# Kernel tuning notes

Hardware: AMD Instinct MI355X
Metric: run time of the kernel (lower is better)

Reference implementation:

```python
"""Hybrid parallel-branch backbone for a diffusion / flow-matching generator over latent tokens.

Inputs:  x (BATCH, SEQ, D_MODEL) noisy latent tokens on a grid of width GRID_W,
         c (BATCH, D_MODEL) conditioning vector, ctx (BATCH, CTX_LEN, D_MODEL) context tokens,
         c_ctx (D_MODEL,) learned constant conditioning for context tokens, plus per-layer weights
         stacked along a leading DEPTH axis.
Output:  latent stream (BATCH, SEQ, D_MODEL).

Each layer: adaLN-modulated pre-RMSNorm -> one combined input projection partitioned among
(A) short gated depthwise-conv mixer, (B) grouped-query attention with QK-norm and 2-D axial
rotary (latent queries see latent + context keys in one softmax), (C) chunked gMLP spatial gating,
plus three per-channel sigmoid branch gates; each branch projected to D_MODEL, gated sum, one
output projection, gated residual; then adaLN-modulated SwiGLU FFN with gated residual.
Context tokens run through the same weights (modulated by c_ctx) and only read context tokens.
"""
import jax, jax.numpy as jnp
from jax import lax

D_MODEL = 1024
BATCH = 2
SEQ = 8192
DEPTH = 4

GRID_W = 64
CTX_LEN = 256
HEAD_DIM = 64
N_Q_HEADS = 8
N_KV_HEADS = 2
GROUP = N_Q_HEADS // N_KV_HEADS
ATTN_WIDTH = N_Q_HEADS * HEAD_DIM
KV_WIDTH = N_KV_HEADS * HEAD_DIM
AXIS_DIM = HEAD_DIM // 2
ROPE_THETA = 10000.0
Q_BLOCK = 128
CONV_WIDTH = D_MODEL // 4
CONV_K = 3
CHUNK = 128
SG_GROUPS = 4
SG_WIDTH = D_MODEL // 4
N_BRANCH = 3
D_FF = -(-8 * D_MODEL // (3 * 256)) * 256
N_MOD = 6
EPS = 1e-6

OFF_Q = 3 * CONV_WIDTH
OFF_K = OFF_Q + ATTN_WIDTH
OFF_V = OFF_K + KV_WIDTH
OFF_U = OFF_V + KV_WIDTH
OFF_SV = OFF_U + SG_WIDTH
OFF_G = OFF_SV + SG_WIDTH
IN_WIDTH = OFF_G + N_BRANCH * D_MODEL


def rms_norm(x, g):
    xf = x.astype(jnp.float32)
    y = xf * lax.rsqrt(jnp.mean(xf * xf, axis=-1, keepdims=True) + EPS)
    return (y * g.astype(jnp.float32)).astype(x.dtype)


def modulate(h, shift, scale):
    return h * (1 + scale) + shift


def adaln(cond, w_mod, b_mod):
    return jnp.split(jax.nn.silu(cond) @ w_mod + b_mod, N_MOD, axis=-1)


def axial_rope_tables(n):
    rows = n // GRID_W
    row = jnp.repeat(jnp.arange(rows, dtype=jnp.float32), GRID_W)
    col = jnp.tile(jnp.arange(GRID_W, dtype=jnp.float32), rows)
    inv_freq = ROPE_THETA ** (-jnp.arange(0, AXIS_DIM, 2, dtype=jnp.float32) / AXIS_DIM)
    ang = jnp.stack([row[:, None] * inv_freq, col[:, None] * inv_freq], axis=1)
    return jnp.cos(ang), jnp.sin(ang)


def apply_rope(x, cos, sin):
    xr = x.astype(jnp.float32).reshape(*x.shape[:-1], 2, 2, AXIS_DIM // 2)
    x1, x2 = xr[..., 0, :], xr[..., 1, :]
    cs, sn = cos[:, None], sin[:, None]
    out = jnp.stack([x1 * cs - x2 * sn, x2 * cs + x1 * sn], axis=-2)
    return out.reshape(x.shape).astype(x.dtype)


def short_conv(z, w):
    zp = jnp.pad(z, ((0, 0), (1, 1), (0, 0)))
    return zp[:, :-2] * w[0] + zp[:, 1:-1] * w[1] + zp[:, 2:] * w[2]


def spatial_gate(u, v, sg_norm, w_s, b_s):
    v = rms_norm(v, sg_norm)
    B, S, _ = v.shape
    vc = v.reshape(B, S // CHUNK, CHUNK, SG_GROUPS, SG_WIDTH // SG_GROUPS)
    mixed = jnp.einsum('gts,bcsgd->bctgd', w_s, vc) + b_s.T[None, None, :, :, None]
    return u * mixed.reshape(B, S, SG_WIDTH)


def gqa_attend(q, k, v):
    s = jnp.einsum('bqhgd,bkhd->bhgqk', q, k).astype(jnp.float32) * (HEAD_DIM ** -0.5)
    p = jax.nn.softmax(s, axis=-1).astype(v.dtype)
    return jnp.einsum('bhgqk,bkhd->bqhgd', p, v)


def attend_blocks(q, k, v):
    B, S = q.shape[:2]
    nb = S // Q_BLOCK
    qb = jnp.moveaxis(q.reshape(B, nb, Q_BLOCK, N_KV_HEADS, GROUP, HEAD_DIM), 1, 0)
    out = lax.map(lambda qi: gqa_attend(qi, k, v), qb)
    return jnp.moveaxis(out, 0, 1).reshape(B, S, ATTN_WIDTH)


def project(h, w_in, q_gain, k_gain):
    p = h @ w_in
    a_b, a_c, a_x, q, k, v, u, sv, g = jnp.split(
        p, (CONV_WIDTH, 2 * CONV_WIDTH, OFF_Q, OFF_K, OFF_V, OFF_U, OFF_SV, OFF_G), axis=-1)
    q = rms_norm(q.reshape(*q.shape[:-1], N_Q_HEADS, HEAD_DIM), q_gain)
    k = rms_norm(k.reshape(*k.shape[:-1], N_KV_HEADS, HEAD_DIM), k_gain)
    v = v.reshape(*v.shape[:-1], N_KV_HEADS, HEAD_DIM)
    return a_b, a_c, a_x, q, k, v, u, sv, g


def project_kv(h, w_in, k_gain):
    k, v = jnp.split(h @ w_in[:, OFF_K:OFF_U], 2, axis=-1)
    k = rms_norm(k.reshape(*k.shape[:-1], N_KV_HEADS, HEAD_DIM), k_gain)
    return k, v.reshape(*v.shape[:-1], N_KV_HEADS, HEAD_DIM)


def merge_branches(a_b, a_c, a_x, attn, u, sv, g, conv_w, sg_norm, w_s, b_s, w_a, w_b, w_c, w_o):
    y_a = (a_b * short_conv(a_c * a_x, conv_w)) @ w_a
    y_b = attn @ w_b
    y_c = spatial_gate(jax.nn.gelu(u), jax.nn.gelu(sv), sg_norm, w_s, b_s) @ w_c
    g_a, g_b, g_c = jnp.split(jax.nn.sigmoid(g), N_BRANCH, axis=-1)
    return (g_a * y_a + g_b * y_b + g_c * y_c) @ w_o


def swiglu(h, w1, w3, w2):
    return (jax.nn.silu(h @ w1) * (h @ w3)) @ w2


def setup_inputs(seed: int = 0) -> dict:
    key = jax.random.key(seed)
    ks = jax.random.split(key, 24)
    f = jnp.float32
    D = D_MODEL

    def nrm(k, shape, scale):
        return jax.random.normal(k, shape, f) * scale

    return {
        'x': nrm(ks[0], (BATCH, SEQ, D), 1.0),
        'c': nrm(ks[1], (BATCH, D), 1.0),
        'ctx': nrm(ks[2], (BATCH, CTX_LEN, D), 1.0),
        'c_ctx': nrm(ks[3], (D,), 1.0),
        'w_mod': nrm(ks[4], (DEPTH, D, N_MOD * D), 0.5 * D ** -0.5),
        'b_mod': nrm(ks[5], (DEPTH, N_MOD * D), 0.02),
        'norm1': 1.0 + nrm(ks[6], (DEPTH, D), 0.02),
        'w_in': nrm(ks[7], (DEPTH, D, IN_WIDTH), D ** -0.5),
        'q_gain': 1.0 + nrm(ks[8], (DEPTH, HEAD_DIM), 0.02),
        'k_gain': 1.0 + nrm(ks[9], (DEPTH, HEAD_DIM), 0.02),
        'conv_w': nrm(ks[10], (DEPTH, CONV_K, CONV_WIDTH), CONV_K ** -0.5),
        'sg_norm': 1.0 + nrm(ks[11], (DEPTH, SG_WIDTH), 0.02),
        'w_s': nrm(ks[12], (DEPTH, SG_GROUPS, CHUNK, CHUNK), CHUNK ** -0.5),
        'b_s': 1.0 + nrm(ks[13], (DEPTH, SG_GROUPS, CHUNK), 0.02),
        'w_a': nrm(ks[14], (DEPTH, CONV_WIDTH, D), CONV_WIDTH ** -0.5),
        'w_b': nrm(ks[15], (DEPTH, ATTN_WIDTH, D), ATTN_WIDTH ** -0.5),
        'w_c': nrm(ks[16], (DEPTH, SG_WIDTH, D), SG_WIDTH ** -0.5),
        'w_o': nrm(ks[17], (DEPTH, D, D), D ** -0.5),
        'norm2': 1.0 + nrm(ks[18], (DEPTH, D), 0.02),
        'w_ff1': nrm(ks[19], (DEPTH, D, D_FF), D ** -0.5),
        'w_ff3': nrm(ks[20], (DEPTH, D, D_FF), D ** -0.5),
        'w_ff2': nrm(ks[21], (DEPTH, D_FF, D), D_FF ** -0.5),
    }


def reference(x, c, ctx, c_ctx, w_mod, b_mod, norm1, w_in, q_gain, k_gain, conv_w, sg_norm,
              w_s, b_s, w_a, w_b, w_c, w_o, norm2, w_ff1, w_ff3, w_ff2):
    n = x.shape[1]
    cos, sin = axial_rope_tables(n)
    B, L = ctx.shape[:2]
    for l in range(DEPTH):
        last = l == DEPTH - 1
        sh1, sc1, gt1, sh2, sc2, gt2 = [m[:, None, :] for m in adaln(c, w_mod[l], b_mod[l])]
        csh1, csc1, cgt1, csh2, csc2, cgt2 = adaln(c_ctx, w_mod[l], b_mod[l])

        h_ctx = modulate(rms_norm(ctx, norm1[l]), csh1, csc1)
        if last:
            k_c, v_c = project_kv(h_ctx, w_in[l], k_gain[l])
        else:
            ca_b, ca_c, ca_x, q_c, k_c, v_c, cu, csv, cg = project(h_ctx, w_in[l], q_gain[l], k_gain[l])
            attn_c = gqa_attend(q_c.reshape(B, L, N_KV_HEADS, GROUP, HEAD_DIM), k_c, v_c)
            attn_c = attn_c.reshape(B, L, ATTN_WIDTH)

        h = modulate(rms_norm(x, norm1[l]), sh1, sc1)
        a_b, a_c, a_x, q, k, v, u, sv, g = project(h, w_in[l], q_gain[l], k_gain[l])
        q = apply_rope(q, cos, sin)
        k = apply_rope(k, cos, sin)
        k_all = jnp.concatenate([k, k_c], axis=1)
        v_all = jnp.concatenate([v, v_c], axis=1)
        attn = attend_blocks(q, k_all, v_all)
        x = x + gt1 * merge_branches(a_b, a_c, a_x, attn, u, sv, g, conv_w[l], sg_norm[l],
                                     w_s[l], b_s[l], w_a[l], w_b[l], w_c[l], w_o[l])
        x = x + gt2 * swiglu(modulate(rms_norm(x, norm2[l]), sh2, sc2), w_ff1[l], w_ff3[l], w_ff2[l])

        if not last:
            ctx = ctx + cgt1 * merge_branches(ca_b, ca_c, ca_x, attn_c, cu, csv, cg, conv_w[l],
                                              sg_norm[l], w_s[l], b_s[l], w_a[l], w_b[l],
                                              w_c[l], w_o[l])
            ctx = ctx + cgt2 * swiglu(modulate(rms_norm(ctx, norm2[l]), csh2, csc2),
                                      w_ff1[l], w_ff3[l], w_ff2[l])
    return x
```

## Files before the change

### kernel.hip

```cpp
#include <hip/hip_runtime.h>
#include <hip/hip_cooperative_groups.h>
#include <hip/hip_bf16.h>
#include <cstdio>
#include <cstdint>
#include <cmath>
namespace cg = cooperative_groups;
namespace pg8 {
#define PG8_LAS __attribute__((address_space(3)))
typedef unsigned short bf16_t;
typedef short bf16x8 __attribute__((ext_vector_type(8)));
typedef float f32x4 __attribute__((ext_vector_type(4)));
typedef unsigned u32x4 __attribute__((ext_vector_type(4)));
constexpr int BM = 256, BK = 64, HALF = 128, HTB = HALF * BK * 2  , STAGE_BYTES = 8 * HTB, NXCD = 8, WGM = 8;

__host__ __device__ __forceinline__ int lds_byte(int r, int c) { const int st = (r >> 4) * 2 + (c >> 5), rr = r & 15, cc = c & 31, ob = rr * 64 + cc * 2; return st * 1024 + (ob ^ (((ob >> 9) & 1) << 5)); }
__host__ __device__ __forceinline__ void stage_rc(int b, int& R, int& C) { const int st = b / 1024, sb = b % 1024, swz = sb ^ (((sb >> 9) & 1) << 5); R = (st >> 1) * 16 + swz / 64; C = (st & 1) * 32 + (swz % 64) / 2; }
__host__ __device__ __forceinline__ int perm32(int rho) { const int n = rho >> 4, i = rho & 15; return 8 * (i >> 2) + 4 * n + (i & 3); }

struct Unit { int pm, pn; };
struct Gemm { const bf16_t* A; const bf16_t* Bt; int M, N, K; };

struct StaticOrder {
    int nM, nN, nwg, G, c;
    __host__ __device__ void init(int M, int N, int G_, int c_) { nM = M / BM; nN = N / BM; nwg = nM * nN; G = G_; c = c_; }
    __host__ __device__ bool next(int i, Unit& u) const {
        const long L = (long)i * G + c; if (L >= nwg) return false;
        int wgid = (int)L; { const int q = nwg / NXCD, r = nwg % NXCD, xcd = wgid % NXCD, off = wgid / NXCD; wgid = (xcd < r ? xcd * (q + 1) : r * (q + 1) + (xcd - r) * q) + off; }
        const int nig = WGM * nN, gid = wgid / nig, fm = gid * WGM, gsz = (nM - fm) < WGM ? (nM - fm) : WGM;
        u.pm = fm + ((wgid % nig) % gsz); u.pn = (wgid % nig) / gsz; return true;
    }
    __device__ __forceinline__ void a_ready(const Unit&) const {}
    __device__ __forceinline__ void done(const Unit&) const {}
};

__device__ __forceinline__ unsigned cvt_pk_bf16(float lo, float hi) { unsigned r; asm volatile("v_cvt_pk_bf16_f32 %0, %1, %2" : "=v"(r) : "v"(lo), "v"(hi)); return r; }
typedef float f32x2 __attribute__((ext_vector_type(2)));
__device__ __forceinline__ float bf_lo(unsigned w) { return __uint_as_float(w << 16); }
__device__ __forceinline__ float bf_hi(unsigned w) { return __uint_as_float(w & 0xffff0000u); }
__device__ __forceinline__ float sigmoid_f(float x) { return __builtin_amdgcn_rcpf(1.0f + __builtin_amdgcn_exp2f(-1.4426950408889634f * x)); }
__device__ __forceinline__ float gelu_tanh_f(float x) { const float in2 = 1.5957691216057308f * (x + 0.044715f * x * x * x); return x * sigmoid_f(in2); }
__device__ __forceinline__ f32x4 act4(f32x4 v, int act) {
    if (act == 1) return (f32x4){gelu_tanh_f(v[0]), gelu_tanh_f(v[1]), gelu_tanh_f(v[2]), gelu_tanh_f(v[3])};
    if (act == 2) return (f32x4){sigmoid_f(v[0]), sigmoid_f(v[1]), sigmoid_f(v[2]), sigmoid_f(v[3])};
    return v;
}
constexpr float ATT_C2 = 0.125f * 1.4426950408889634f;
typedef unsigned u32x2 __attribute__((ext_vector_type(2)));
struct EpiInProj {
    static constexpr bool PERM = true, AFTER_DRAIN = false;
    bf16_t *PCONV, *Q, *Kb, *Vb, *PSG, *PG; const float *qg, *kg, *cosT, *sinT;
    __device__ __forceinline__ void operator()(const f32x4 (&acc)[2][2][4][2], const Unit& u, int wr, int wc, int fr, int fq) const {
        const int row0 = u.pm * BM + wr * 64 + fr, pn = u.pn;
        if (pn >= 3 && pn < 6) {
            const bool isq = pn < 5, isv = (pn == 5) && (wc >= 2), latent = u.pm < 64;
            const float* gp = isq ? qg : kg;
            f32x4 gn[2][2];
#pragma unroll
            for (int bj = 0; bj < 2; ++bj)
#pragma unroll
                for (int n = 0; n < 2; ++n) gn[bj][n] = *(const f32x4*)(gp + 32 * bj + 16 * n + 4 * fq);
#pragma unroll
            for (int ai = 0; ai < 2; ++ai)
#pragma unroll
                for (int m = 0; m < 4; ++m) {
                    const int row = row0 + ai * HALF + m * 16;
                    f32x4 v[2][2];
#pragma unroll
                    for (int bj = 0; bj < 2; ++bj)
#pragma unroll
                        for (int n = 0; n < 2; ++n) v[bj][n] = acc[ai][bj][m][n];
                    if (!isv) {
                        float ss = 0.f;
#pragma unroll
                        for (int bj = 0; bj < 2; ++bj)
#pragma unroll
                            for (int n = 0; n < 2; ++n) { const f32x4 x = v[bj][n]; ss += (x[0] * x[0] + x[1] * x[1]) + (x[2] * x[2] + x[3] * x[3]); }
                        ss += __shfl_xor(ss, 16); ss += __shfl_xor(ss, 32);
                        const float r = (1.0f / sqrtf(ss * (1.0f / 64.0f) + 1e-6f)) * (isq ? ATT_C2 : 1.0f);
#pragma unroll
                        for (int bj = 0; bj < 2; ++bj)
#pragma unroll
                            for (int n = 0; n < 2; ++n) v[bj][n] = v[bj][n] * gn[bj][n] * r;
                        if (latent) {
                            const int t = row & 8191;
#pragma unroll
                            for (int bj = 0; bj < 2; ++bj) {
                                const f32x4 c = *(const f32x4*)(cosT + t * 32 + bj * 16 + 4 * fq), s = *(const f32x4*)(sinT + t * 32 + bj * 16 + 4 * fq);
                                const f32x4 x1 = v[bj][0], x2 = v[bj][1];
                                v[bj][0] = x1 * c - x2 * s; v[bj][1] = x2 * c + x1 * s;
                            }
                        }
                    }
                    bf16_t* dst;
                    if (isq) dst = Q + (size_t)row * 512 + (pn - 3) * 256 + wc * 64;
                    else {
                        const int rc = row - 16384;
                        const size_t kvrow = latent ? (size_t)((row >> 13) * 8448 + (row & 8191)) : (size_t)((rc >> 8) * 8448 + 8192 + (rc & 255));
                        dst = isv ? Vb + kvrow * 128 + (wc - 2) * 64 : Kb + kvrow * 128 + wc * 64;
                    }
#pragma unroll
                    for (int bj = 0; bj < 2; ++bj)
#pragma unroll
                        for (int n = 0; n < 2; ++n) { u32x2 w; w.x = cvt_pk_bf16(v[bj][n][0], v[bj][n][1]); w.y = cvt_pk_bf16(v[bj][n][2], v[bj][n][3]);
                            *(u32x2*)(dst + 32 * bj + 16 * n + 4 * fq) = w; }
                }
        } else {
            bf16_t* base; int ld, colt, act;
            if (pn < 3) { base = PCONV; ld = 768; colt = pn * 256; act = 0; }
            else if (pn < 8) { base = PSG; ld = 512; colt = (pn - 6) * 256; act = 1; }
            else { base = PG; ld = 3072; colt = (pn - 8) * 256; act = 2; }
            const int col0 = colt + wc * 32 + 8 * fq;
#pragma unroll
            for (int ai = 0; ai < 2; ++ai)
#pragma unroll
                for (int m = 0; m < 4; ++m) { bf16_t* rowp = base + (size_t)(row0 + ai * HALF + m * 16) * ld + col0;
#pragma unroll
                    for (int bj = 0; bj < 2; ++bj) { const f32x4 v0 = act4(acc[ai][bj][m][0], act), v1 = act4(acc[ai][bj][m][1], act);
                        u32x4 w; w.x = cvt_pk_bf16(v0[0], v0[1]); w.y = cvt_pk_bf16(v0[2], v0[3]); w.z = cvt_pk_bf16(v1[0], v1[1]); w.w = cvt_pk_bf16(v1[2], v1[3]);
                        *(u32x4*)(rowp + bj * HALF) = w; } }
        }
    }
};
template <int MODE> struct EpiMerge {
    static constexpr bool PERM = true, AFTER_DRAIN = false;
    const bf16_t* PG; int goff; float* zf; bf16_t* z;
    __device__ __forceinline__ void operator()(const f32x4 (&acc)[2][2][4][2], const Unit& u, int wr, int wc, int fr, int fq) const {
        const int row0 = u.pm * BM + wr * 64 + fr, col0 = u.pn * BM + wc * 32 + 8 * fq;
#pragma unroll
        for (int ai = 0; ai < 2; ++ai)
#pragma unroll
            for (int m = 0; m < 4; ++m) { const size_t row = (size_t)(row0 + ai * HALF + m * 16);
#pragma unroll
                for (int bj = 0; bj < 2; ++bj) { const int col = col0 + bj * HALF;
                    const u32x4 gw = *(const u32x4*)(PG + row * 3072 + goff + col);
                    f32x4 v0 = acc[ai][bj][m][0] * (f32x4){bf_lo(gw.x), bf_hi(gw.x), bf_lo(gw.y), bf_hi(gw.y)};
                    f32x4 v1 = acc[ai][bj][m][1] * (f32x4){bf_lo(gw.z), bf_hi(gw.z), bf_lo(gw.w), bf_hi(gw.w)};
                    float* zp = zf + row * 1024 + col;
                    if (MODE >= 1) { v0 = v0 + *(const f32x4*)zp; v1 = v1 + *(const f32x4*)(zp + 4); }
                    if (MODE <= 1) { *(f32x4*)zp = v0; *(f32x4*)(zp + 4) = v1; }
                    else { u32x4 w; w.x = cvt_pk_bf16(v0[0], v0[1]); w.y = cvt_pk_bf16(v0[2], v0[3]); w.z = cvt_pk_bf16(v1[0], v1[1]); w.w = cvt_pk_bf16(v1[2], v1[3]);
                        *(u32x4*)(z + row * 1024 + col) = w; } } }
    }
};
struct EpiResid {
    static constexpr bool PERM = false, AFTER_DRAIN = false;
    float* xlat; float* xctx; const float* modl; int gidx;
    __device__ __forceinline__ void operator()(const f32x4 (&acc)[2][2][4][2], const Unit& u, int wr, int wc, int fr, int fq) const {
        const int row0 = u.pm * BM + wr * 64 + fr, col0 = u.pn * BM + wc * 32 + 4 * fq;
        const bool latent = u.pm < 64; const int src = latent ? (u.pm >> 5) : 2;
        f32x4 gt[2][2];
#pragma unroll
        for (int bj = 0; bj < 2; ++bj)
#pragma unroll
            for (int n = 0; n < 2; ++n) gt[bj][n] = *(const f32x4*)(modl + src * 6144 + gidx * 1024 + col0 + bj * HALF + n * 16);
#pragma unroll
        for (int ai = 0; ai < 2; ++ai)
#pragma unroll
            for (int m = 0; m < 4; ++m) { const int row = row0 + ai * HALF + m * 16;
                float* xp = (latent ? xlat + (size_t)row * 1024 : xctx + (size_t)(row - 16384) * 1024) + col0;
#pragma unroll
                for (int bj = 0; bj < 2; ++bj)
#pragma unroll
                    for (int n = 0; n < 2; ++n) { float* p = xp + bj * HALF + n * 16; *(f32x4*)p = *(const f32x4*)p + gt[bj][n] * acc[ai][bj][m][n]; } }
    }
};
struct EpiSwiGLU {
    static constexpr bool PERM = true, AFTER_DRAIN = false;
    bf16_t* HFF;
    __device__ __forceinline__ void operator()(const f32x4 (&acc)[2][2][4][2], const Unit& u, int wr, int wc, int fr, int fq) const {
        const int row0 = u.pm * BM + wr * 64 + fr, col0 = u.pn * HALF + wc * 32 + 8 * fq;
#pragma unroll
        for (int ai = 0; ai < 2; ++ai)
#pragma unroll
            for (int m = 0; m < 4; ++m) { const size_t row = (size_t)(row0 + ai * HALF + m * 16);
                const f32x4 a0 = acc[ai][0][m][0], a1 = acc[ai][0][m][1], b0 = acc[ai][1][m][0], b1 = acc[ai][1][m][1];
                f32x4 h0, h1;
#pragma unroll
                for (int j = 0; j < 4; ++j) { h0[j] = a0[j] * sigmoid_f(a0[j]) * b0[j]; h1[j] = a1[j] * sigmoid_f(a1[j]) * b1[j]; }
                u32x4 w; w.x = cvt_pk_bf16(h0[0], h0[1]); w.y = cvt_pk_bf16(h0[2], h0[3]); w.z = cvt_pk_bf16(h1[0], h1[1]); w.w = cvt_pk_bf16(h1[2], h1[3]);
                *(u32x4*)(HFF + row * 2816 + col0) = w; }
    }
};
template <class Epi, class Sched, bool ALIGN_EPI = false, bool SP2 = false>
__device__ __forceinline__ void gemm_phase(PG8_LAS unsigned char* lds, const Gemm g, const Sched& S, const Epi& E) {
    int tid_ = threadIdx.x; asm volatile("" : "+v"(tid_)); const int tid = tid_, wid = __builtin_amdgcn_readfirstlane(tid >> 6), lane = tid & 63, wr = wid >> 2, wc = wid & 3, fr = lane & 15, fq = lane >> 4;
    int K_ = g.K; asm volatile("" : "+s"(K_)); const int K = K_, nt = K / BK;
    unsigned voffA[2], voffB[2];
#pragma unroll
    for (int i = 0; i < 2; ++i) { int R, C; stage_rc(tid * 16 + i * 8192, R, C); const int Rb = Epi::PERM ? ((R & ~31) + perm32(R & 31)) : R;
        voffA[i] = (unsigned)(R * K + C) * 2u; voffB[i] = (unsigned)(Rb * K + C) * 2u; }
    const size_t kstep = (size_t)(BK * 2);
    const size_t hstep = (size_t)HALF * K * 2;
    const size_t tstep = 2 * hstep;
    const unsigned ldsw = (unsigned)wid * 1024u;
    const int aoff = lds_byte(wr * 64 + fr, fq * 8), boff = lds_byte(wc * 32 + fr, fq * 8);
#define PG8_SA(b, h) (((b) * 2 + (h)) * HTB)
#define PG8_SB(b, h) ((4 + (b) * 2 + (h)) * HTB)
#define PG8_STAGE(bufoff, gbase, voff) do { _Pragma("unroll") for (int _i = 0; _i < 2; ++_i) \
        __builtin_amdgcn_global_load_lds((const unsigned*)((const char*)(gbase) + (voff)[_i]), (PG8_LAS unsigned*)(lds + (bufoff) + ldsw + _i * 8192), 16, 0, 0); } while (0)
#define PG8_LDA(dst, b, h) do { _Pragma("unroll") for (int m = 0; m < 4; ++m) _Pragma("unroll") for (int k = 0; k < 2; ++k) dst[m][k] = *(const PG8_LAS bf16x8*)(lds + PG8_SA(b, h) + aoff + m * 2048 + k * 1024); } while (0)
#define PG8_LDB(dst, b, h) do { _Pragma("unroll") for (int n = 0; n < 2; ++n) _Pragma("unroll") for (int k = 0; k < 2; ++k) dst[n][k] = *(const PG8_LAS bf16x8*)(lds + PG8_SB(b, h) + boff + n * 2048 + k * 1024); } while (0)
#define PG8_MMA(ai, bj, At, Bt) do { __builtin_amdgcn_s_setprio(1); _Pragma("unroll") for (int m = 0; m < 4; ++m) _Pragma("unroll") for (int n = 0; n < 2; ++n) _Pragma("unroll") for (int k = 0; k < 2; ++k) \
        acc[ai][bj][m][n] = __builtin_amdgcn_mfma_f32_16x16x32_bf16(Bt[n][k], At[m][k], acc[ai][bj][m][n], 0, 0, 0); __builtin_amdgcn_s_setprio(0); } while (0)
#define PG8_WAIT_V(n) asm volatile("s_waitcnt vmcnt(" #n ")" ::: "memory")
#define PG8_WAIT_L(n) asm volatile("s_waitcnt lgkmcnt(" #n ")" ::: "memory")
#define PG8_BAR __builtin_amdgcn_s_barrier()
#define PG8_SCHED __builtin_amdgcn_sched_barrier(0)
    Unit cur, nxt; int ui = 0;
    if (!S.next(0, cur)) return;
    f32x4 acc[2][2][4][2];
#pragma unroll
    for (int a = 0; a < 2; ++a)
#pragma unroll
        for (int b = 0; b < 2; ++b)
#pragma unroll
            for (int m = 0; m < 4; ++m)
#pragma unroll
                for (int n = 0; n < 2; ++n) acc[a][b][m][n] = (f32x4){0.f, 0.f, 0.f, 0.f};
    bf16x8 At[4][2], B0[2][2], B1[2][2];
    const char* cA = (const char*)g.A + (size_t)cur.pm * tstep; const char* cB = (const char*)g.Bt + (size_t)cur.pn * tstep;
    S.a_ready(cur);
    if constexpr (SP2) {
        PG8_STAGE(PG8_SB(0, 0), cB, voffB); PG8_STAGE(PG8_SB(0, 1), cB + hstep, voffB); PG8_STAGE(PG8_SA(0, 0), cA, voffA); PG8_STAGE(PG8_SA(0, 1), cA + hstep, voffA);
        if (wr == 1) PG8_BAR;
        PG8_WAIT_V(2); PG8_BAR;
        PG8_STAGE(PG8_SB(1, 0), cB + kstep, voffB); PG8_STAGE(PG8_SA(1, 0), cA + kstep, voffA); PG8_STAGE(PG8_SB(1, 1), cB + hstep + kstep, voffB);
        PG8_WAIT_V(6); PG8_BAR;
    } else {
        PG8_STAGE(PG8_SB(0, 0), cB, voffB); PG8_STAGE(PG8_SA(0, 0), cA, voffA); PG8_STAGE(PG8_SB(0, 1), cB + hstep, voffB); PG8_STAGE(PG8_SA(0, 1), cA + hstep, voffA);
        if (wr == 1) PG8_BAR;
        PG8_WAIT_V(4); PG8_BAR;
        PG8_STAGE(PG8_SB(1, 0), cB + kstep, voffB); PG8_STAGE(PG8_SA(1, 0), cA + kstep, voffA); PG8_STAGE(PG8_SB(1, 1), cB + hstep + kstep, voffB);
        PG8_WAIT_V(6); PG8_BAR;
    }
    for (;;) {
        const bool has_next = S.next(ui + 1, nxt);
        const char* nA = has_next ? (const char*)g.A + (size_t)nxt.pm * tstep : cA; const char* nB = has_next ? (const char*)g.Bt + (size_t)nxt.pn * tstep : cB;
        for (int t = 0; t < nt; t += 2) {
            const bool last = (t == nt - 2);
            const char* a1 = cA + (size_t)(t + 1) * kstep;
            const char* a2 = last ? nA : cA + (size_t)(t + 2) * kstep; const char* b2 = last ? nB : cB + (size_t)(t + 2) * kstep;
            const char* a3 = a2 + kstep; const char* b3 = b2 + kstep;
            if (last && has_next) S.a_ready(nxt);
            if constexpr (SP2) {
            PG8_LDB(B0, 0, 0); PG8_LDB(B1, 0, 1); PG8_SCHED; PG8_LDA(At, 0, 0); PG8_STAGE(PG8_SA(1, 1), a1 + hstep, voffA);
            PG8_WAIT_V(8); PG8_WAIT_L(0); PG8_BAR; PG8_MMA(0, 0, At, B0); PG8_MMA(0, 1, At, B1); PG8_BAR; PG8_SCHED;
            PG8_LDA(At, 0, 1); PG8_STAGE(PG8_SB(0, 0), b2, voffB); PG8_STAGE(PG8_SB(0, 1), b2 + hstep, voffB); PG8_STAGE(PG8_SA(0, 0), a2, voffA);
            PG8_WAIT_V(8); PG8_WAIT_L(0); PG8_BAR; PG8_MMA(1, 0, At, B0); PG8_MMA(1, 1, At, B1); PG8_BAR; PG8_SCHED;
            PG8_LDB(B0, 1, 0); PG8_LDB(B1, 1, 1); PG8_SCHED; PG8_LDA(At, 1, 0); PG8_STAGE(PG8_SA(0, 1), a2 + hstep, voffA);
            PG8_WAIT_V(8); PG8_WAIT_L(0); PG8_BAR; PG8_MMA(0, 0, At, B0); PG8_MMA(0, 1, At, B1); PG8_BAR; PG8_SCHED;
            PG8_LDA(At, 1, 1); PG8_STAGE(PG8_SB(1, 0), b3, voffB); PG8_STAGE(PG8_SB(1, 1), b3 + hstep, voffB); PG8_STAGE(PG8_SA(1, 0), a3, voffA);
            PG8_WAIT_V(8); PG8_WAIT_L(0); PG8_BAR; PG8_MMA(1, 0, At, B0); PG8_MMA(1, 1, At, B1); PG8_BAR; PG8_SCHED;
            } else {
            PG8_LDB(B0, 0, 0); PG8_SCHED; PG8_LDA(At, 0, 0); PG8_STAGE(PG8_SA(1, 1), a1 + hstep, voffA);
            PG8_WAIT_L(8); PG8_BAR; PG8_WAIT_L(0); PG8_MMA(0, 0, At, B0); PG8_BAR; PG8_SCHED;
            PG8_LDB(B1, 0, 1); PG8_STAGE(PG8_SB(0, 0), b2, voffB);
            PG8_BAR; PG8_WAIT_L(0); PG8_MMA(0, 1, At, B1); PG8_BAR;
            PG8_LDA(At, 0, 1); PG8_STAGE(PG8_SA(0, 0), a2, voffA);
            PG8_BAR; PG8_WAIT_L(0); PG8_MMA(1, 0, At, B0); PG8_BAR; PG8_SCHED;
            PG8_STAGE(PG8_SB(0, 1), b2 + hstep, voffB);
            PG8_WAIT_V(6); PG8_BAR; PG8_MMA(1, 1, At, B1); PG8_BAR;
            PG8_LDB(B0, 1, 0); PG8_SCHED; PG8_LDA(At, 1, 0); PG8_STAGE(PG8_SA(0, 1), a2 + hstep, voffA);
            PG8_WAIT_L(8); PG8_BAR; PG8_WAIT_L(0); PG8_MMA(0, 0, At, B0); PG8_BAR; PG8_SCHED;
            PG8_LDB(B1, 1, 1); PG8_STAGE(PG8_SB(1, 0), b3, voffB);
            PG8_BAR; PG8_WAIT_L(0); PG8_MMA(0, 1, At, B1); PG8_BAR;
            PG8_LDA(At, 1, 1); PG8_STAGE(PG8_SA(1, 0), a3, voffA);
            PG8_BAR; PG8_WAIT_L(0); PG8_MMA(1, 0, At, B0); PG8_BAR; PG8_SCHED;
            PG8_STAGE(PG8_SB(1, 1), b3 + hstep, voffB);
            PG8_WAIT_V(6); PG8_BAR; PG8_MMA(1, 1, At, B1); PG8_BAR;
            }
        }
        if constexpr (ALIGN_EPI) { if (wr == 0) PG8_BAR; }
        if constexpr (!Epi::AFTER_DRAIN) { E(acc, cur, wr, wc, fr, fq); S.done(cur); }
        if (!has_next) break;
#pragma unroll
        for (int a = 0; a < 2; ++a)
#pragma unroll
            for (int b = 0; b < 2; ++b)
#pragma unroll
                for (int m = 0; m < 4; ++m)
#pragma unroll
                    for (int n = 0; n < 2; ++n) acc[a][b][m][n] = (f32x4){0.f, 0.f, 0.f, 0.f};
        cur = nxt; cA = nA; cB = nB; ++ui;
        if constexpr (ALIGN_EPI) { if (wr == 1) PG8_BAR; }
    }
    PG8_WAIT_V(0);
    if constexpr (!ALIGN_EPI) { if (wr == 0) PG8_BAR; }
    PG8_BAR;
    if constexpr (Epi::AFTER_DRAIN) { E.fused(acc, cur, wr, wc, fr, fq, lds, wid, lane); S.done(cur); }
#undef PG8_SA
#undef PG8_SB
#undef PG8_STAGE
#undef PG8_LDA
#undef PG8_LDB
#undef PG8_MMA
#undef PG8_WAIT_V
#undef PG8_WAIT_L
#undef PG8_BAR
#undef PG8_SCHED
}
}
#include <hip/hip_bf16.h>
#include <cmath>
namespace attn_body {
using bf16=__hip_bfloat16;
using bf16x8=__attribute__((ext_vector_type(8)))short;
using s16x4=__attribute__((ext_vector_type(4)))short;
using f32x16=__attribute__((ext_vector_type(16)))float;
using u32x4=__attribute__((ext_vector_type(4)))unsigned;
constexpr int D=64,QP=512,KP=128;
constexpr int NW=8,QBLK=32,QB=QBLK*NW,KVBLK=64;
constexpr int ATTN_UNIT_ROWS=QB;
__device__ __forceinline__ int crow(int r,int hi){return (r&3)+8*(r>>2)+4*hi;}
#define SBAR() __builtin_amdgcn_sched_barrier(0)
__device__ __forceinline__ void cmask(f32x16&p0,f32x16&p1,int jb,int qrel,int hi){
  const float NEG=-INFINITY; int kb=64*jb+4*hi;
  #pragma unroll
  for(int r=0;r<16;++r){int kv=kb+(r&3)+8*(r>>2); if(kv>qrel)p0[r]=NEG; if(kv+32>qrel)p1[r]=NEG;}
}

constexpr int NSLOT=3, SLOTB=8192;
constexpr int LDS_K=0, LDS_V=NSLOT*SLOTB, LDS_WS=2*NSLOT*SLOTB, LDS_OST=LDS_WS+NW*64*4, LDS_BYTES=LDS_OST+NW*4096;
constexpr float C2=0.125f*1.4426950408889634f;
__device__ __forceinline__ void glds16(const void*gsrc,unsigned lds_dst){unsigned keep;
  asm volatile("s_mov_b32 %0, m0\n\ts_mov_b32 m0, %2\n\ts_nop 0\n\tglobal_load_lds_dwordx4 %1, off\n\ts_mov_b32 m0, %0":"=&s"(keep):"v"(gsrc),"s"(lds_dst):"memory");}
__device__ __forceinline__ float max3f(float a,float b,float c){float r;asm("v_max3_f32 %0, %1, %2, %3":"=v"(r):"v"(a),"v"(b),"v"(c));return r;}
__device__ __forceinline__ float max2f(float a,float b){float r;asm("v_max_f32_e32 %0, %1, %2":"=v"(r):"v"(a),"v"(b));return r;}
__device__ __forceinline__ float fadd_s(float a,float b){float r;asm("v_add_f32_e32 %0, %1, %2":"=v"(r):"v"(a),"v"(b));return r;}
__device__ __forceinline__ float fsub_s(float a,float b){float r;asm("v_sub_f32_e32 %0, %1, %2":"=v"(r):"v"(a),"v"(b));return r;}
typedef float f32x2_t __attribute__((ext_vector_type(2))); typedef __bf16 bf16x2_t __attribute__((ext_vector_type(2)));
__device__ __forceinline__ unsigned cvtpk_s(float lo,float hi){f32x2_t v={lo,hi};bf16x2_t b=__builtin_convertvector(v,bf16x2_t);return __builtin_bit_cast(unsigned,b);}
#define WAIT_BAR(N) asm volatile("s_waitcnt vmcnt(" #N ") lgkmcnt(0)\n\ts_barrier":::"memory")

__device__ __forceinline__ void qkt(f32x16&p0,f32x16&p1,const char*Kslot,const bf16x8*qr,const f32x16&negm,int r32,int hi){
  const char*kb=Kslot+hi*1024+r32*16;
  #pragma unroll
  for(int d0=0;d0<4;++d0){
    const bf16x8 b0=*reinterpret_cast<const bf16x8*>(kb+d0*2048);
    const bf16x8 b1=*reinterpret_cast<const bf16x8*>(kb+d0*2048+512);
    if(d0==0){p0=__builtin_amdgcn_mfma_f32_32x32x16_bf16(b0,qr[0],negm,0,0,0);p1=__builtin_amdgcn_mfma_f32_32x32x16_bf16(b1,qr[0],negm,0,0,0);}
    else{p0=__builtin_amdgcn_mfma_f32_32x32x16_bf16(b0,qr[d0],p0,0,0,0);p1=__builtin_amdgcn_mfma_f32_32x32x16_bf16(b1,qr[d0],p1,0,0,0);}}
}
typedef __attribute__((address_space(3))) const char* lds_cptr;
typedef short v4i16_t __attribute__((ext_vector_type(4)));
__device__ __forceinline__ void kload8(bf16x8*kf,lds_cptr kp){
  kf[0]=*(const __attribute__((address_space(3))) bf16x8*)(kp);      kf[1]=*(const __attribute__((address_space(3))) bf16x8*)(kp+512);
  kf[2]=*(const __attribute__((address_space(3))) bf16x8*)(kp+2048); kf[3]=*(const __attribute__((address_space(3))) bf16x8*)(kp+2560);
  kf[4]=*(const __attribute__((address_space(3))) bf16x8*)(kp+4096); kf[5]=*(const __attribute__((address_space(3))) bf16x8*)(kp+4608);
  kf[6]=*(const __attribute__((address_space(3))) bf16x8*)(kp+6144); kf[7]=*(const __attribute__((address_space(3))) bf16x8*)(kp+6656);
}
__device__ __forceinline__ void kload2(bf16x8*kf,lds_cptr kp,int j){ kf[2*j]=*(const __attribute__((address_space(3))) bf16x8*)(kp+j*2048); kf[2*j+1]=*(const __attribute__((address_space(3))) bf16x8*)(kp+j*2048+512); }
__device__ __forceinline__ s16x4 vtr(lds_cptr p){ return __builtin_bit_cast(s16x4,__builtin_amdgcn_ds_read_tr16_b64_v4i16((__attribute__((address_space(3))) v4i16_t*)p)); }
__device__ __forceinline__ float rowmax(const f32x16&p0,const f32x16&p1){
  float a=max3f(p0[0],p0[1],p1[0]),b=max3f(p0[2],p0[3],p1[1]);a=max3f(a,p1[2],p1[3]);
  #pragma unroll
  for(int r=4;r<16;r+=4){a=max3f(a,p0[r],p0[r+1]);b=max3f(b,p0[r+2],p0[r+3]);a=max3f(a,p1[r],p1[r+1]);b=max3f(b,p1[r+2],p1[r+3]);}
  const float m=max2f(a,b);
  auto rr=__builtin_amdgcn_permlane32_swap(__float_as_uint(m),__float_as_uint(m),false,false);
  return max2f(__uint_as_float(rr[0]),__uint_as_float(rr[1]));
}
__device__ __forceinline__ void pv(f32x16*o,int vb,bf16x8 pa0,bf16x8 pa1,bf16x8 pa2,bf16x8 pa3){
  #pragma unroll
  for(int d0=0;d0<2;++d0){s16x4 lo[4],hi[4];
    #pragma unroll
    for(int ks=0;ks<4;++ks){
      asm volatile("ds_read_b64_tr_b16 %0,%1 offset:%c2":"=&v"(lo[ks]):"v"(vb),"i"(d0*4096+ks*1024):"memory");
      asm volatile("ds_read_b64_tr_b16 %0,%1 offset:%c2":"=&v"(hi[ks]):"v"(vb),"i"(d0*4096+ks*1024+512):"memory");}
    asm volatile("s_waitcnt lgkmcnt(0)":::"memory");SBAR();
    #define PK(k) (bf16x8){lo[k][0],lo[k][1],lo[k][2],lo[k][3],hi[k][0],hi[k][1],hi[k][2],hi[k][3]}
    o[d0]=__builtin_amdgcn_mfma_f32_32x32x16_bf16(pa0,PK(0),o[d0],0,0,0);
    o[d0]=__builtin_amdgcn_mfma_f32_32x32x16_bf16(pa1,PK(1),o[d0],0,0,0);
    o[d0]=__builtin_amdgcn_mfma_f32_32x32x16_bf16(pa2,PK(2),o[d0],0,0,0);
    o[d0]=__builtin_amdgcn_mfma_f32_32x32x16_bf16(pa3,PK(3),o[d0],0,0,0);
    #undef PK
  }
}

#ifndef ATTN_STORE16
#define ATTN_STORE16(p,v) (*(u32x4*)(p)=(v))
#endif
template<int THRL> __device__ __forceinline__ void attn_unit(long qrow0,int h,long kvrow0,int NT,const bf16*Q,const bf16*__restrict__ K,const bf16*__restrict__ V,bf16*O,char*shm){
  int tid_=threadIdx.x; asm volatile("":"+v"(tid_)); const int tid=tid_,lane=tid&63,r32=lane&31,hi=lane>>5; const int wid=__builtin_amdgcn_readfirstlane(tid>>6);
  const bf16*Qw=Q+(qrow0+wid*QBLK)*QP+h*D;
  const bf16*Kh=K+kvrow0*KP+(h>>2)*D,*Vh=V+kvrow0*KP+(h>>2)*D;
  const unsigned lds0=(unsigned)(uintptr_t)shm;
  float*wsf=(float*)(shm+LDS_WS)+wid*64;
  const bf16*ksrc=Kh+(long)lane*KP+wid*8;
  const bf16*vsrc=Vh+(long)(16*(wid&3)+(lane>>2))*KP+(wid>>2)*32+(lane&3)*8;
  const unsigned kdst=lds0+LDS_K+wid*1024, vdst=lds0+LDS_V+wid*1024;
  #define DMA_K(t,slot) glds16(ksrc+(long)(t)*KVBLK*KP,(unsigned)__builtin_amdgcn_readfirstlane(kdst+(slot)))
  #define DMA_V(t,slot) glds16(vsrc+(long)(t)*KVBLK*KP,(unsigned)__builtin_amdgcn_readfirstlane(vdst+(slot)))
  const int vb0=(int)(lds0+LDS_V)+((lane>>4)&1)*32+(lane&3)*8+(4*hi+((lane&15)>>2))*64;
  const char*Kbase=shm+LDS_K; bf16x8 kf[8];
  const lds_cptr shm3=(lds_cptr)shm; const lds_cptr kp0=shm3+LDS_K+hi*1024+r32*16; const lds_cptr vp0=shm3+LDS_V+((lane>>4)&1)*32+(lane&3)*8+(4*hi+((lane&15)>>2))*64;
  DMA_K(0,0);DMA_V(0,0);DMA_K(1,SLOTB);
  bf16x8 qr[4];
  #pragma unroll
  for(int d0=0;d0<4;++d0)qr[d0]=*reinterpret_cast<const bf16x8*>(&Qw[(long)r32*QP+d0*16+hi*8]);
  float mhat=0.f,l_reg=0.f;f32x16 o[2];o[0]=f32x16{};o[1]=f32x16{};f32x16 negm=f32x16{};asm volatile("":"+v"(negm));
  #define CMASK(P0,P1,t) do{}while(0)
  bool resc=false;
  #define START(P0,P1) do{ const float rm=rowmax(P0,P1); resc=false; \
    { const float dl=rm; mhat=fadd_s(mhat,dl); \
      _Pragma("unroll") for(int r=0;r<16;++r){P0[r]=fsub_s(P0[r],dl);P1[r]=fsub_s(P1[r],dl);} \
      _Pragma("unroll") for(int r=0;r<16;++r)negm[r]=-mhat; asm volatile("":"+v"(negm)); } \
    _Pragma("unroll") for(int r=0;r<16;++r)P0[r]=__builtin_amdgcn_exp2f(P0[r]); }while(0)
  #define RESC() do{ if(resc){ asm volatile("s_waitcnt lgkmcnt(0)":::"memory"); \
      _Pragma("unroll") for(int d_=0;d_<2;++d_) _Pragma("unroll") for(int r=0;r<16;++r)o[d_][r]*=wsf[crow(r,hi)]; } }while(0)
  f32x16 pA0,pA1,pB0,pB1;
  int sl_prev=0,sl_cur=0,sl_next=SLOTB;
  #define ROT() do{sl_prev=sl_cur;sl_cur=sl_next;sl_next=(sl_next==(NSLOT-1)*SLOTB)?0:sl_next+SLOTB;}while(0)
  DMA_K(2,2*SLOTB);
  WAIT_BAR(3);
  qkt(pA0,pA1,Kbase,qr,negm,r32,hi);asm volatile("s_nop 15\n\ts_nop 7":"+v"(pA0),"+v"(pA1));CMASK(pA0,pA1,0);
  START(pA0,pA1);
  _Pragma("unroll") for(int r=0;r<16;++r)pA1[r]=__builtin_amdgcn_exp2f(pA1[r]);
  WAIT_BAR(0);
  DMA_K(3,0);DMA_V(1,SLOTB);
  ROT();
  kload8(kf,kp0+sl_cur);
  WAIT_BAR(2);
  s16x4 vlo[8],vhi[8]; u32x4 pw0,pw1,pw2,pw3;
  #define PKW(P,B) cvtpk_s(P[B],P[B+1])
  #define PAF(k) __builtin_bit_cast(bf16x8,pw##k)
  #define VFR(i) (bf16x8){vlo[i][0],vlo[i][1],vlo[i][2],vlo[i][3],vhi[i][0],vhi[i][1],vhi[i][2],vhi[i][3]}
  #define PIN(x) asm volatile("":"+v"(x))
  #define MX3(a,b,c) __builtin_fmaxf(__builtin_fmaxf((a),(b)),(c))
  #define GAPA(MF,A0,A1,A2,A3,W0,W1,PW) do{ MF; sacc+=A0; sacc+=A1; sacc+=A2; sacc+=A3; PIN(sacc); W0; W1; PIN(PW); SBAR(); }while(0)
  #define EX(v) __builtin_amdgcn_exp2f(v)
  #define GAPB(MF,X,B) do{ MF; X[B]=EX(X[B]); X[B+1]=EX(X[B+1]); X[B+2]=EX(X[B+2]); X[B+3]=EX(X[B+3]); PIN(X); SBAR(); }while(0)
  #define VRD(i) do{ vlo[i]=vtr(vp_+(((i)>>2)*4096+((i)&3)*1024)); vhi[i]=vtr(vp_+(((i)>>2)*4096+((i)&3)*1024+512)); }while(0)
  #define KRD(G,j) do{ if(G){ kload2(kf,kp0+sl_next,j); SBAR(); } }while(0)
  #define STEP(C0,C1,P0,P1,t,GK,GV,GL) do{ SBAR(); \
    const lds_cptr vp_=vp0+sl_prev; \
    VRD(0); SBAR(); float sacc=(P0[0]+P0[1]); \
    GAPA(C0=__builtin_amdgcn_mfma_f32_32x32x16_bf16(kf[0],qr[0],negm,0,0,0), P0[2],P0[3],P0[4],P0[5],     pw0[0]=PKW(P0,0), pw0[1]=PKW(P0,2), pw0); \
    VRD(4); SBAR(); GAPA(C1=__builtin_amdgcn_mfma_f32_32x32x16_bf16(kf[1],qr[0],negm,0,0,0), P0[6],P0[7],P0[8],P0[9],     pw0[2]=PKW(P0,4), pw0[3]=PKW(P0,6), pw0); \
    VRD(1); SBAR(); GAPA(C0=__builtin_amdgcn_mfma_f32_32x32x16_bf16(kf[2],qr[1],C0,0,0,0),   P0[10],P0[11],P0[12],P0[13], pw1[0]=PKW(P0,8), pw1[1]=PKW(P0,10), pw1); \
    VRD(5); SBAR(); GAPA(C1=__builtin_amdgcn_mfma_f32_32x32x16_bf16(kf[3],qr[1],C1,0,0,0),   P0[14],P0[15],P1[0],P1[1],   pw1[2]=PKW(P0,12),pw1[3]=PKW(P0,14), pw1); \
    VRD(2); SBAR(); GAPA(C0=__builtin_amdgcn_mfma_f32_32x32x16_bf16(kf[4],qr[2],C0,0,0,0),   P1[2],P1[3],P1[4],P1[5],     pw2[0]=PKW(P1,0), pw2[1]=PKW(P1,2), pw2); \
    VRD(6); SBAR(); GAPA(C1=__builtin_amdgcn_mfma_f32_32x32x16_bf16(kf[5],qr[2],C1,0,0,0),   P1[6],P1[7],P1[8],P1[9],     pw2[2]=PKW(P1,4), pw2[3]=PKW(P1,6), pw2); \
    VRD(3); SBAR(); GAPA(C0=__builtin_amdgcn_mfma_f32_32x32x16_bf16(kf[6],qr[3],C0,0,0,0),   P1[10],P1[11],P1[12],P1[13], pw3[0]=PKW(P1,8), pw3[1]=PKW(P1,10), pw3); \
    VRD(7); SBAR(); GAPA(C1=__builtin_amdgcn_mfma_f32_32x32x16_bf16(kf[7],qr[3],C1,0,0,0),   P1[14],P1[15],0.f,0.f,       pw3[2]=PKW(P1,12),pw3[3]=PKW(P1,14), pw3); \
    l_reg+=sacc; \
    if(GK){DMA_K((t)+3,sl_cur);} if(GV){DMA_V((t)+1,sl_next);} \
    CMASK(C0,C1,t); \
    { float a=MX3(C0[0],C0[1],C1[0]),b=MX3(C0[2],C0[3],C1[1]); a=MX3(a,C1[2],C1[3]); \
      _Pragma("unroll") for(int r=4;r<16;r+=4){a=MX3(a,C0[r],C0[r+1]);b=MX3(b,C0[r+2],C0[r+3]);a=MX3(a,C1[r],C1[r+1]);b=MX3(b,C1[r+2],C1[r+3]);} \
      float rm=__builtin_fmaxf(a,b); { auto rr=__builtin_amdgcn_permlane32_swap(__float_as_uint(rm),__float_as_uint(rm),false,false); rm=__builtin_fmaxf(__uint_as_float(rr[0]),__uint_as_float(rr[1])); } \
      resc=false; \
      if(__builtin_expect(__any(rm>(float)THRL),0)){ const float dl=__builtin_fmaxf(rm,0.f); mhat+=dl; \
        _Pragma("unroll") for(int r=0;r<16;++r){C0[r]-=dl;C1[r]-=dl;} \
        _Pragma("unroll") for(int r=0;r<16;++r)negm[r]=-mhat; asm volatile("":"+v"(negm)); \
        const float f=__builtin_amdgcn_exp2f(-dl); l_reg*=f; if(hi==0)wsf[r32]=f; resc=true; } } \
    SBAR(); \
    GAPB(o[0]=__builtin_amdgcn_mfma_f32_32x32x16_bf16(PAF(0),VFR(0),o[0],0,0,0), C0,0); \
    GAPB(o[1]=__builtin_amdgcn_mfma_f32_32x32x16_bf16(PAF(0),VFR(4),o[1],0,0,0), C0,4); \
    KRD(GL,0); GAPB(o[0]=__builtin_amdgcn_mfma_f32_32x32x16_bf16(PAF(1),VFR(1),o[0],0,0,0), C0,8); \
    KRD(GL,1); GAPB(o[1]=__builtin_amdgcn_mfma_f32_32x32x16_bf16(PAF(1),VFR(5),o[1],0,0,0), C0,12); \
    KRD(GL,2); GAPB(o[0]=__builtin_amdgcn_mfma_f32_32x32x16_bf16(PAF(2),VFR(2),o[0],0,0,0), C1,0); \
    KRD(GL,3); GAPB(o[1]=__builtin_amdgcn_mfma_f32_32x32x16_bf16(PAF(2),VFR(6),o[1],0,0,0), C1,4); \
    GAPB(o[0]=__builtin_amdgcn_mfma_f32_32x32x16_bf16(PAF(3),VFR(3),o[0],0,0,0), C1,8); \
    GAPB(o[1]=__builtin_amdgcn_mfma_f32_32x32x16_bf16(PAF(3),VFR(7),o[1],0,0,0), C1,12); \
    }while(0)
  int t=1;
  #undef CMASK
  #define CMASK(P0,P1,t) do{}while(0)
  for(;t+5<NT;t+=2){
    STEP(pB0,pB1,pA0,pA1,t,true,true,true);     WAIT_BAR(2); RESC(); ROT();
    STEP(pA0,pA1,pB0,pB1,t+1,true,true,true);   WAIT_BAR(2); RESC(); ROT();
  }
  #undef CMASK
  #define CMASK(P0,P1,t) do{}while(0)
  #define ENDW(tt) do{ if((tt)+3<NT){WAIT_BAR(2);} else if((tt)+2<NT){WAIT_BAR(1);} else {WAIT_BAR(0);} }while(0)
  for(;t+1<NT;t+=2){
    STEP(pB0,pB1,pA0,pA1,t,(t+3<NT),(t+1<NT),(t+1<NT));       ENDW(t);   RESC(); ROT();
    STEP(pA0,pA1,pB0,pB1,t+1,(t+4<NT),(t+2<NT),(t+2<NT));     ENDW(t+1); RESC(); ROT();
  }
  STEP(pB0,pB1,pA0,pA1,NT-1,false,false,false); RESC();
  { float sacc=pB0[0]+pB0[1]; _Pragma("unroll") for(int r=2;r<16;++r)sacc+=pB0[r]; _Pragma("unroll") for(int r=0;r<16;++r)sacc+=pB1[r]; l_reg+=sacc;
    pw0=(u32x4){PKW(pB0,0),PKW(pB0,2),PKW(pB0,4),PKW(pB0,6)};pw1=(u32x4){PKW(pB0,8),PKW(pB0,10),PKW(pB0,12),PKW(pB0,14)};pw2=(u32x4){PKW(pB1,0),PKW(pB1,2),PKW(pB1,4),PKW(pB1,6)};pw3=(u32x4){PKW(pB1,8),PKW(pB1,10),PKW(pB1,12),PKW(pB1,14)};
    SBAR(); pv(o,vb0+sl_cur,PAF(0),PAF(1),PAF(2),PAF(3)); }
  #undef PKW
  #undef PAF
  #undef VFR
  #undef PIN
  #undef MX3
  #undef GAPA
  #undef GAPB
  #undef EX
  #undef VRD
  #undef KRD
  #undef STEP
  #undef ENDW
  {auto rr=__builtin_amdgcn_permlane32_swap(__float_as_uint(l_reg),__float_as_uint(l_reg),false,false);l_reg=__uint_as_float(rr[0])+__uint_as_float(rr[1]);}
  if(hi==0)wsf[32+r32]=l_reg;asm volatile("s_waitcnt lgkmcnt(0)":::"memory");
  float rli[16];
  #pragma unroll
  for(int r=0;r<16;++r)rli[r]=__builtin_amdgcn_rcpf(wsf[32+crow(r,hi)]);
  bf16*Ow=O+(qrow0+wid*QBLK)*QP+h*D;
  { bf16*stg=(bf16*)(shm+LDS_OST)+wid*2048;
    #pragma unroll
    for(int r=0;r<16;++r){const int orow=crow(r,hi);
      #pragma unroll
      for(int d0=0;d0<2;++d0)stg[orow*64+d0*32+r32]=__float2bfloat16(o[d0][r]*rli[r]);}
    asm volatile("s_waitcnt lgkmcnt(0)":::"memory");
    #pragma unroll
    for(int i=0;i<4;++i){const int row=i*8+(lane>>3),ch=lane&7; const u32x4 v=*(const u32x4*)(stg+row*64+ch*8); ATTN_STORE16(Ow+(long)row*QP+ch*8,v);} }
  asm volatile("s_waitcnt lgkmcnt(0)\n\ts_barrier":::"memory");
  #undef DMA_K
  #undef DMA_V
  #undef CMASK
  #undef START
  #undef RESC
  #undef ROT
}
constexpr int ATTN_LDS_BYTES=LDS_BYTES;
#undef SBAR
#undef WAIT_BAR
}
#define LAS __attribute__((address_space(3)))
typedef unsigned short bf16;
typedef unsigned v4u __attribute__((ext_vector_type(4)));
typedef unsigned v2u __attribute__((ext_vector_type(2)));
typedef float f32x4 __attribute__((ext_vector_type(4)));
#ifndef MK_MULTI
#define MK_MULTI 0
#endif
constexpr int NWAVES = 8, NTHREADS = 512;
constexpr int DMODEL = 1024, DEPTH = 4, ML = 16384, MC = 512, MT = ML + MC;
constexpr int INW = 5120, DFF = 2816, NMODW = 6144;
constexpr int NPHASE = 1 + 8 * DEPTH;
constexpr size_t MiB = 1u << 20;
constexpr size_t WS_MOD = 0, WS_COS = 1 * MiB, WS_SIN = 2 * MiB, WS_CTX = 3 * MiB, WS_W = 6 * MiB, WS_H = 38 * MiB, WS_Q = 72 * MiB, WS_K = 89 * MiB, WS_V = 94 * MiB,
                 WS_ZA = 99 * MiB, WS_ZB = 108 * MiB, WS_ZC = 125 * MiB, WS_ZF = 134 * MiB, WS_P = 200 * MiB;
constexpr size_t P_CONV = 0, P_SG = (size_t)MT * 768 * 2, P_G = P_SG + (size_t)MT * 512 * 2, WS_END = WS_P + P_G + (size_t)MT * 3072 * 2;
constexpr size_t WO_IN = 0, WO_A = WO_IN + 5120 * 1024, WO_B = WO_A + 1024 * 256, WO_C = WO_B + 1024 * 512, WO_O = WO_C + 1024 * 256, WO_13 = WO_O + 1024 * 1024,
                 WO_2 = WO_13 + 5632 * 1024, WO_END = WO_2 + 1024 * 2816;
static_assert(WO_END * 2 <= 32 * MiB && (size_t)MT * 1024 * 2 <= 34 * MiB && (size_t)MT * 1024 * 4 <= 66 * MiB && (size_t)MT * 2816 * 2 <= WS_END - WS_P, "ws map");
constexpr int LDS_BYTES = 147456;

__device__ __forceinline__ unsigned f2bf(float f) { unsigned u = __builtin_bit_cast(unsigned, f); return (u + 0x7fffu + ((u >> 16) & 1u)) >> 16; }
__device__ __forceinline__ unsigned pk2(float lo, float hi) { return f2bf(lo) | (f2bf(hi) << 16); }
__device__ __forceinline__ float bflo(unsigned w) { return __uint_as_float(w << 16); }
__device__ __forceinline__ float bfhi(unsigned w) { return __uint_as_float(w & 0xffff0000u); }
__device__ __forceinline__ float wave_sum(float v) {
#pragma unroll
    for (int o = 1; o < 64; o <<= 1) v += __shfl_xor(v, o);
    return v;
}
__device__ __forceinline__ int inproj_src_col(int nn) {
    if (nn < 768 || nn >= 1536) return nn;
    const int q = nn - 768, tile = q >> 8, p = q & 255, bj = p >> 7, wc = (p >> 5) & 3, fq = (p >> 3) & 3, n = (p >> 2) & 1, j = p & 3;
    return 768 + tile * 256 + wc * 64 + 32 * bj + 16 * n + 4 * fq + j;
}
template <int MODE> __device__ __forceinline__ void transpose_item(const float* W, const float* W3, int K, int N, bf16* WT, LAS float* scr, int item, int nblk, int lane) {
    const int kb = item / nblk, nb = item % nblk, k0 = 64 * kb, n0 = 32 * nb, nn = n0 + (lane & 31);
    const float* src;
    if (MODE == 0) src = W + nn;
    else if (MODE == 1) src = W + inproj_src_col(nn);
    else { const int tile = nn >> 8, p = nn & 255; src = ((p >> 7) ? W3 : W) + 128 * tile + (p & 127); }
#pragma unroll 8
    for (int i = 0; i < 32; ++i) { const int kk = 2 * i + (lane >> 5); scr[kk * 33 + (lane & 31)] = src[(size_t)(k0 + kk) * N]; }
    asm volatile("s_waitcnt lgkmcnt(0)" ::: "memory");
    const int c = lane & 7;
#pragma unroll
    for (int j = 0; j < 4; ++j) { const int n = (lane >> 3) + 8 * j; const LAS float* s = scr + (8 * c) * 33 + n;
        v4u o; o.x = pk2(s[0 * 33], s[1 * 33]); o.y = pk2(s[2 * 33], s[3 * 33]); o.z = pk2(s[4 * 33], s[5 * 33]); o.w = pk2(s[6 * 33], s[7 * 33]);
        *(v4u*)(WT + (size_t)(n0 + n) * K + k0 + 8 * c) = o; }
    asm volatile("s_waitcnt lgkmcnt(0)" ::: "memory");
}
struct Args { const float* in[22]; float* out; unsigned char* ws; int ph_lo, ph_hi; };

__global__ void __launch_bounds__(NTHREADS, 2) fwd_kernel(Args a) {
    extern __shared__ __attribute__((aligned(16))) unsigned char lds[];
#define PTRS() \
    int tid_ = threadIdx.x; asm volatile("" : "+v"(tid_)); const int tid = tid_, lane = tid & 63, wave = __builtin_amdgcn_readfirstlane(tid >> 6); \
    int bx = blockIdx.x, G = gridDim.x; asm volatile("" : "+s"(bx), "+s"(G)); const int vcu = (G % 8 == 0) ? (bx % 8) * (G / 8) + bx / 8 : bx; (void)vcu; (void)tid; \
    const int gw = bx * NWAVES + wave, NGW = G * NWAVES; (void)gw; (void)NGW; (void)lane; \
    unsigned char* ws = a.ws; asm volatile("" : "+s"(ws)); \
    float* const modv = (float*)(ws + WS_MOD); float* const cosT = (float*)(ws + WS_COS); float* const sinT = (float*)(ws + WS_SIN); float* const xctx = (float*)(ws + WS_CTX); \
    bf16* const Wb = (bf16*)(ws + WS_W); bf16* const H = (bf16*)(ws + WS_H); bf16* const Qb = (bf16*)(ws + WS_Q); bf16* const Kb = (bf16*)(ws + WS_K); bf16* const Vb = (bf16*)(ws + WS_V); \
    bf16* const ZA = (bf16*)(ws + WS_ZA); bf16* const ZB = (bf16*)(ws + WS_ZB); bf16* const ZC = (bf16*)(ws + WS_ZC); float* const ZF = (float*)(ws + WS_ZF); \
    bf16* const PCONV = (bf16*)(ws + WS_P + P_CONV); bf16* const PSG = (bf16*)(ws + WS_P + P_SG); bf16* const PG = (bf16*)(ws + WS_P + P_G); bf16* const HFF = (bf16*)(ws + WS_P); \
    bf16* const Zb = H; float* const xlat = a.out; LAS unsigned char* const ldsl = (LAS unsigned char*)lds; \
    (void)modv; (void)cosT; (void)sinT; (void)xctx; (void)Wb; (void)Qb; (void)Kb; (void)Vb; (void)ZA; (void)ZB; (void)ZC; (void)ZF; (void)PCONV; (void)PSG; (void)PG; (void)HFF; (void)Zb; (void)xlat; (void)ldsl; \
    const int l = (ph - 1) >> 3; const bool last = (l == DEPTH - 1); const float* const modl = modv + (size_t)l * 3 * NMODW; const int Mrows = last ? ML : MT; (void)modl; (void)Mrows; (void)last;

#define CONVERT_WEIGHTS(l) do { \
        LAS float* scr = (LAS float*)ldsl + wave * (64 * 33); \
        for (int it = gw; it < 7808; it += NGW) { int r = it; \
            if (r < 2560) { transpose_item<1>(a.in[7] + (size_t)(l) * 1024 * INW, nullptr, 1024, INW, Wb + WO_IN, scr, r, 160, lane); continue; } r -= 2560; \
            if (r < 128) { transpose_item<0>(a.in[14] + (size_t)(l) * 256 * 1024, nullptr, 256, 1024, Wb + WO_A, scr, r, 32, lane); continue; } r -= 128; \
            if (r < 256) { transpose_item<0>(a.in[15] + (size_t)(l) * 512 * 1024, nullptr, 512, 1024, Wb + WO_B, scr, r, 32, lane); continue; } r -= 256; \
            if (r < 128) { transpose_item<0>(a.in[16] + (size_t)(l) * 256 * 1024, nullptr, 256, 1024, Wb + WO_C, scr, r, 32, lane); continue; } r -= 128; \
            if (r < 512) { transpose_item<0>(a.in[17] + (size_t)(l) * 1024 * 1024, nullptr, 1024, 1024, Wb + WO_O, scr, r, 32, lane); continue; } r -= 512; \
            if (r < 2816) { transpose_item<2>(a.in[19] + (size_t)(l) * 1024 * DFF, a.in[20] + (size_t)(l) * 1024 * DFF, 1024, DFF, Wb + WO_13, scr, r, 176, lane); continue; } r -= 2816; \
            transpose_item<0>(a.in[21] + (size_t)(l) * DFF * 1024, nullptr, DFF, 1024, Wb + WO_2, scr, r, 32, lane); } \
        __syncthreads(); } while (0)

#define NORM_ROWS(normw, modl, shidx, scidx, nrows) do { \
        for (int r = gw; r < (nrows); r += NGW) { const bool latent = r < ML; const float* xrow = latent ? xlat + (size_t)r * 1024 : xctx + (size_t)(r - ML) * 1024; \
            const int src = latent ? (r >> 13) : 2; const float* shp = (modl) + src * NMODW + (shidx) * 1024; const float* scp = (modl) + src * NMODW + (scidx) * 1024; \
            f32x4 v[4]; float ss = 0.f; \
            _Pragma("unroll") for (int j = 0; j < 4; ++j) { v[j] = *((const f32x4*)xrow + lane + 64 * j); ss += (v[j][0] * v[j][0] + v[j][1] * v[j][1]) + (v[j][2] * v[j][2] + v[j][3] * v[j][3]); } \
            const float rinv = 1.0f / sqrtf(wave_sum(ss) * (1.0f / 1024.0f) + 1e-6f); \
            _Pragma("unroll") for (int j = 0; j < 4; ++j) { const f32x4 gg = *((const f32x4*)(normw) + lane + 64 * j), s4 = *((const f32x4*)scp + lane + 64 * j), h4 = *((const f32x4*)shp + lane + 64 * j); \
                const f32x4 o = v[j] * rinv * gg * (s4 + 1.0f) + h4; v2u w; w.x = pk2(o[0], o[1]); w.y = pk2(o[2], o[3]); *((v2u*)(H + (size_t)r * 1024) + lane + 64 * j) = w; } } } while (0)

    for (int ph = a.ph_lo; ph < a.ph_hi; ++ph) {
        if (ph == 0) { PTRS();
            if (bx < 96) {
                LAS float* sil = (LAS float*)ldsl + 8 * 64 * 33; LAS float* red = sil + 3072;
                for (int i = tid; i < 3072; i += NTHREADS) { const int src = i >> 10, k = i & 1023; const float v = src < 2 ? a.in[1][src * 1024 + k] : a.in[3][k]; sil[i] = v / (1.0f + expf(-v)); }
                __syncthreads();
                const int j0 = bx * 256, l = j0 / NMODW, jj = j0 % NMODW;
                const float* Wm = a.in[4] + (size_t)l * 1024 * NMODW + jj + 4 * lane;
                f32x4 a0 = {0.f, 0.f, 0.f, 0.f}, a1 = a0, a2 = a0;
#pragma unroll 8
                for (int k = wave * 128; k < wave * 128 + 128; ++k) { const f32x4 w = *(const f32x4*)(Wm + (size_t)k * NMODW); a0 += w * sil[k]; a1 += w * sil[1024 + k]; a2 += w * sil[2048 + k]; }
#pragma unroll
                for (int j = 0; j < 4; ++j) { red[(wave * 3 + 0) * 256 + 4 * lane + j] = a0[j]; red[(wave * 3 + 1) * 256 + 4 * lane + j] = a1[j]; red[(wave * 3 + 2) * 256 + 4 * lane + j] = a2[j]; }
                __syncthreads();
                for (int i = tid; i < 768; i += NTHREADS) { const int src = i >> 8, ci = i & 255; float s = a.in[5][l * NMODW + jj + ci];
#pragma unroll
                    for (int w = 0; w < 8; ++w) s += red[(w * 3 + src) * 256 + ci];
                    modv[(l * 3 + src) * NMODW + jj + ci] = s; }
                __syncthreads();
            }
            CONVERT_WEIGHTS(0);
            { const int gt = bx * NTHREADS + tid, NT_ = G * NTHREADS;
              const f32x4* x4 = (const f32x4*)a.in[0]; f32x4* o4 = (f32x4*)xlat;
              for (int i = gt; i < ML * 1024 / 4; i += NT_) o4[i] = x4[i];
              const f32x4* c4 = (const f32x4*)a.in[2]; f32x4* oc4 = (f32x4*)xctx;
              for (int i = gt; i < MC * 1024 / 4; i += NT_) oc4[i] = c4[i];
              for (int i = gt; i < 8192 * 32; i += NT_) { const int t = i >> 5, ax = (i >> 4) & 1, f = i & 15; const float pos = (float)(ax ? (t & 63) : (t >> 6));
                  const float invf = powf(10000.0f, -(float)(2 * f) / 32.0f); const float ang = pos * invf; cosT[i] = cosf(ang); sinT[i] = sinf(ang); } }
        } else {
            const int s = (ph - 1) & 7;
            if (s == 0) { PTRS();
                if (l > 0) CONVERT_WEIGHTS(l);
                NORM_ROWS(a.in[6] + l * 1024, modl, 0, 1, MT);
            } else if (s == 1) { PTRS();
                pg8::Gemm g{H, Wb + WO_IN, MT, INW, 1024}; pg8::StaticOrder S; S.init(MT, INW, G, bx);
                pg8::EpiInProj E{PCONV, Qb, Kb, Vb, PSG, PG, a.in[8] + l * 64, a.in[9] + l * 64, cosT, sinT};
                pg8::gemm_phase<pg8::EpiInProj, pg8::StaticOrder, true, true>(ldsl, g, S, E);
            } else if (s == 2) { PTRS();
                const int upb = (512 + G - 1) / G;
                for (int i = 0; i < upb; ++i) { const int uid = vcu * upb + i; if (uid >= 512) break;
                    const int bhk = uid >> 7, rem = uid & 127, hg = rem >> 5, qb = rem & 31, b = bhk >> 1, h = (bhk & 1) * 4 + hg;
                    attn_body::attn_unit<8>((long)b * 8192 + qb * 256, h, (long)b * 8448, 132, (const attn_body::bf16*)Qb, (const attn_body::bf16*)Kb, (const attn_body::bf16*)Vb, (attn_body::bf16*)ZB, (char*)lds); }
                if (!last) for (int uid = vcu; uid < 16; uid += G) { const int b = uid >> 3, h = uid & 7;
                    attn_body::attn_unit<8>((long)ML + b * 256, h, (long)b * 8448 + 8192, 4, (const attn_body::bf16*)Qb, (const attn_body::bf16*)Kb, (const attn_body::bf16*)Vb, (attn_body::bf16*)ZB, (char*)lds); }
                __syncthreads();
                { const float* cw = a.in[10] + l * 768 + 4 * lane; const f32x4 w0 = *(const f32x4*)cw, w1 = *(const f32x4*)(cw + 256), w2 = *(const f32x4*)(cw + 512);
                  for (int r = gw; r < Mrows; r += NGW) { const bool latent = r < ML; const int pos = latent ? (r & 8191) : ((r - ML) & 255), len = latent ? 8192 : 256;
                      const bf16* p = PCONV + (size_t)r * 768 + 4 * lane;
                      const v2u ab = *(const v2u*)p, c0 = *(const v2u*)(p + 256), x0 = *(const v2u*)(p + 512);
                      v2u cm = {0u, 0u}, xm = cm, cp = cm, xp = cm;
                      if (pos > 0) { cm = *(const v2u*)(p - 768 + 256); xm = *(const v2u*)(p - 768 + 512); }
                      if (pos < len - 1) { cp = *(const v2u*)(p + 768 + 256); xp = *(const v2u*)(p + 768 + 512); }
                      const f32x4 pm = {bflo(cm.x) * bflo(xm.x), bfhi(cm.x) * bfhi(xm.x), bflo(cm.y) * bflo(xm.y), bfhi(cm.y) * bfhi(xm.y)};
                      const f32x4 p0 = {bflo(c0.x) * bflo(x0.x), bfhi(c0.x) * bfhi(x0.x), bflo(c0.y) * bflo(x0.y), bfhi(c0.y) * bfhi(x0.y)};
                      const f32x4 pp = {bflo(cp.x) * bflo(xp.x), bfhi(cp.x) * bfhi(xp.x), bflo(cp.y) * bflo(xp.y), bfhi(cp.y) * bfhi(xp.y)};
                      const f32x4 av = {bflo(ab.x), bfhi(ab.x), bflo(ab.y), bfhi(ab.y)};
                      const f32x4 o = av * (w0 * pm + w1 * p0 + w2 * pp);
                      v2u w; w.x = pk2(o[0], o[1]); w.y = pk2(o[2], o[3]); *(v2u*)(ZA + (size_t)r * 256 + 4 * lane) = w; } }
                { LAS float* Wl = (LAS float*)ldsl; LAS float* Vl = Wl + 128 * 129;
                  const int nitems = (Mrows / 128) * 4;
                  for (int item = bx; item < nitems; item += G) { const int chunk = item >> 2, g = item & 3, rb = chunk * 128;
                      for (int i = 0; i < 16; ++i) { const int srow = 16 * wave + i; const v2u raw = *(const v2u*)(PSG + (size_t)(rb + srow) * 512 + 256 + 4 * lane);
                          const f32x4 f = {bflo(raw.x), bfhi(raw.x), bflo(raw.y), bfhi(raw.y)};
                          const float ss = wave_sum((f[0] * f[0] + f[1] * f[1]) + (f[2] * f[2] + f[3] * f[3])); const float rinv = 1.0f / sqrtf(ss * (1.0f / 256.0f) + 1e-6f);
                          if ((lane >> 4) == g) { const int d = 4 * (lane & 15); const f32x4 gn = *(const f32x4*)(a.in[11] + l * 256 + g * 64 + d);
                              *(LAS f32x4*)(Vl + srow * 64 + d) = f * rinv * gn; } }
                      const float* Wg = a.in[12] + (size_t)(l * 4 + g) * 128 * 128;
#pragma unroll
                      for (int i = 0; i < 8; ++i) { const int idx = tid * 4 + i * 2048, t = idx >> 7, s0 = idx & 127; const f32x4 w = *(const f32x4*)(Wg + idx);
                          Wl[t * 129 + s0] = w[0]; Wl[t * 129 + s0 + 1] = w[1]; Wl[t * 129 + s0 + 2] = w[2]; Wl[t * 129 + s0 + 3] = w[3]; }
                      __syncthreads();
                      const int t = tid >> 2, dq = tid & 3;
                      f32x4 ac[4]; ac[0] = (f32x4){0.f, 0.f, 0.f, 0.f}; ac[1] = ac[0]; ac[2] = ac[0]; ac[3] = ac[0];
#pragma unroll 4
                      for (int s2 = 0; s2 < 128; ++s2) { const float w = Wl[t * 129 + s2];
#pragma unroll
                          for (int q = 0; q < 4; ++q) ac[q] += w * *(const LAS f32x4*)(Vl + s2 * 64 + dq * 16 + 4 * q); }
                      const float bias = a.in[13][(l * 4 + g) * 128 + t];
                      const size_t row = (size_t)(rb + t);
                      const v4u u0 = *(const v4u*)(PSG + row * 512 + g * 64 + dq * 16), u1 = *(const v4u*)(PSG + row * 512 + g * 64 + dq * 16 + 8);
                      v4u o0, o1;
                      o0.x = pk2(bflo(u0.x) * (ac[0][0] + bias), bfhi(u0.x) * (ac[0][1] + bias)); o0.y = pk2(bflo(u0.y) * (ac[0][2] + bias), bfhi(u0.y) * (ac[0][3] + bias));
                      o0.z = pk2(bflo(u0.z) * (ac[1][0] + bias), bfhi(u0.z) * (ac[1][1] + bias)); o0.w = pk2(bflo(u0.w) * (ac[1][2] + bias), bfhi(u0.w) * (ac[1][3] + bias));
                      o1.x = pk2(bflo(u1.x) * (ac[2][0] + bias), bfhi(u1.x) * (ac[2][1] + bias)); o1.y = pk2(bflo(u1.y) * (ac[2][2] + bias), bfhi(u1.y) * (ac[2][3] + bias));
                      o1.z = pk2(bflo(u1.z) * (ac[3][0] + bias), bfhi(u1.z) * (ac[3][1] + bias)); o1.w = pk2(bflo(u1.w) * (ac[3][2] + bias), bfhi(u1.w) * (ac[3][3] + bias));
                      *(v4u*)(ZC + row * 256 + g * 64 + dq * 16) = o0; *(v4u*)(ZC + row * 256 + g * 64 + dq * 16 + 8) = o1;
                      __syncthreads(); } }
            } else if (s == 3) { PTRS();
                pg8::StaticOrder S; S.init(Mrows, 1024, G, bx);
                { pg8::Gemm g{ZA, Wb + WO_A, Mrows, 1024, 256}; pg8::EpiMerge<0> E{PG, 0, ZF, Zb}; pg8::gemm_phase<pg8::EpiMerge<0>, pg8::StaticOrder, true, true>(ldsl, g, S, E); }
                { pg8::Gemm g{ZB, Wb + WO_B, Mrows, 1024, 512}; pg8::EpiMerge<1> E{PG, 1024, ZF, Zb}; pg8::gemm_phase<pg8::EpiMerge<1>, pg8::StaticOrder, true, true>(ldsl, g, S, E); }
                { pg8::Gemm g{ZC, Wb + WO_C, Mrows, 1024, 256}; pg8::EpiMerge<2> E{PG, 2048, ZF, Zb}; pg8::gemm_phase<pg8::EpiMerge<2>, pg8::StaticOrder, true, true>(ldsl, g, S, E); }
            } else if (s == 4) { PTRS();
                pg8::Gemm g{Zb, Wb + WO_O, Mrows, 1024, 1024}; pg8::StaticOrder S; S.init(Mrows, 1024, G, bx);
                pg8::EpiResid E{xlat, xctx, modl, 2}; pg8::gemm_phase<pg8::EpiResid, pg8::StaticOrder, true, true>(ldsl, g, S, E);
            } else if (s == 5) { PTRS();
                NORM_ROWS(a.in[18] + l * 1024, modl, 3, 4, Mrows);
            } else if (s == 6) { PTRS();
                pg8::Gemm g{H, Wb + WO_13, Mrows, 2 * DFF, 1024}; pg8::StaticOrder S; S.init(Mrows, 2 * DFF, G, bx);
                pg8::EpiSwiGLU E{HFF}; pg8::gemm_phase<pg8::EpiSwiGLU, pg8::StaticOrder, true, true>(ldsl, g, S, E);
            } else { PTRS();
                pg8::Gemm g{HFF, Wb + WO_2, Mrows, 1024, DFF}; pg8::StaticOrder S; S.init(Mrows, 1024, G, bx);
                pg8::EpiResid E{xlat, xctx, modl, 5}; pg8::gemm_phase<pg8::EpiResid, pg8::StaticOrder, true, true>(ldsl, g, S, E);
            }
        }
        if (ph + 1 < a.ph_hi) { asm volatile("s_waitcnt vmcnt(0)" ::: "memory"); cg::this_grid().sync(); }
    }
}

extern "C" void kernel_launch(void* const* d_in, const int* in_sizes, int n_in, void* d_out, int out_size, void* d_ws, size_t ws_size, hipStream_t stream) {
    static int grid = 0;
    if (grid == 0) {
        if (n_in != 22 || ws_size < WS_END) { fprintf(stderr, "kernel_launch: unexpected n_in %d / ws %zu (need %zu)\n", n_in, ws_size, (size_t)WS_END); grid = -1; return; }
        int dev = 0, cus = 0, per_cu = 0;
        (void)hipGetDevice(&dev); (void)hipDeviceGetAttribute(&cus, hipDeviceAttributeMultiprocessorCount, dev);
        if (hipFuncSetAttribute((const void*)fwd_kernel, hipFuncAttributeMaxDynamicSharedMemorySize, LDS_BYTES) != hipSuccess) { fprintf(stderr, "kernel_launch: hipFuncSetAttribute failed\n"); grid = -1; return; }
        if (hipOccupancyMaxActiveBlocksPerMultiprocessor(&per_cu, (const void*)fwd_kernel, NTHREADS, LDS_BYTES) != hipSuccess || per_cu < 1) { (void)hipGetLastError(); per_cu = 1; }
        grid = cus * per_cu; if (grid <= 0) grid = 256;
    }
    if (grid < 0) return;
    Args a{};
    for (int i = 0; i < 22; ++i) a.in[i] = (const float*)d_in[i];
    a.out = (float*)d_out; a.ws = (unsigned char*)d_ws;
#if MK_MULTI
    for (int ph = 0; ph < NPHASE; ++ph) { a.ph_lo = ph; a.ph_hi = ph + 1; hipLaunchKernelGGL(fwd_kernel, dim3(grid), dim3(NTHREADS), LDS_BYTES, stream, a); }
#else
    a.ph_lo = 0; a.ph_hi = NPHASE;
    void* args[] = {&a};
    hipError_t e = hipLaunchCooperativeKernel((const void*)fwd_kernel, dim3(grid), dim3(NTHREADS), args, LDS_BYTES, stream);
    if (e != hipSuccess) fprintf(stderr, "cooperative launch failed: %s (grid %d)\n", hipGetErrorString(e), grid);
#endif
}
```

Measured before the change: 5.557 ms.

## Replace cooperative grid sync with hierarchical per-XCD atomic barrier and global address-space pointers

Swaps cg::this_grid().sync() between phases for a custom two-level barrier. Blocks first count in per-XCD counters, then one leader per XCD bumps a top-level counter, with spin timeouts as a safety net. It also tags all workspace and input pointers as address_space(1) so the compiler emits global rather than flat memory instructions. The aim is cheaper phase barriers and leaner memory ops, at the cost of a hipMemsetAsync per launch to clear the barrier words. Correctness depends on the relaxed atomics and fences being right, and a spin timeout would silently break out of the barrier.

```diff
diff --git a/kernel.hip b/kernel.hip
--- a/kernel.hip
+++ b/kernel.hip
@@ -5,6 +5,7 @@
 #include <cstdint>
 #include <cmath>
 namespace cg = cooperative_groups;
+
 namespace pg8 {
 #define PG8_LAS __attribute__((address_space(3)))
 typedef unsigned short bf16_t;
@@ -46,19 +47,20 @@
 }
 constexpr float ATT_C2 = 0.125f * 1.4426950408889634f;
 typedef unsigned u32x2 __attribute__((ext_vector_type(2)));
+#define GAS __attribute__((address_space(1)))
 struct EpiInProj {
     static constexpr bool PERM = true, AFTER_DRAIN = false;
-    bf16_t *PCONV, *Q, *Kb, *Vb, *PSG, *PG; const float *qg, *kg, *cosT, *sinT;
+    GAS bf16_t *PCONV, *Q, *Kb, *Vb, *PSG, *PG; const GAS float *qg, *kg, *cosT, *sinT;
     __device__ __forceinline__ void operator()(const f32x4 (&acc)[2][2][4][2], const Unit& u, int wr, int wc, int fr, int fq) const {
         const int row0 = u.pm * BM + wr * 64 + fr, pn = u.pn;
         if (pn >= 3 && pn < 6) {
             const bool isq = pn < 5, isv = (pn == 5) && (wc >= 2), latent = u.pm < 64;
-            const float* gp = isq ? qg : kg;
+            const GAS float* gp = isq ? qg : kg;
             f32x4 gn[2][2];
 #pragma unroll
             for (int bj = 0; bj < 2; ++bj)
 #pragma unroll
-                for (int n = 0; n < 2; ++n) gn[bj][n] = *(const f32x4*)(gp + 32 * bj + 16 * n + 4 * fq);
+                for (int n = 0; n < 2; ++n) gn[bj][n] = *(const GAS f32x4*)(gp + 32 * bj + 16 * n + 4 * fq);
 #pragma unroll
             for (int ai = 0; ai < 2; ++ai)
 #pragma unroll
@@ -85,13 +87,13 @@
                             const int t = row & 8191;
 #pragma unroll
                             for (int bj = 0; bj < 2; ++bj) {
-                                const f32x4 c = *(const f32x4*)(cosT + t * 32 + bj * 16 + 4 * fq), s = *(const f32x4*)(sinT + t * 32 + bj * 16 + 4 * fq);
+                                const f32x4 c = *(const GAS f32x4*)(cosT + t * 32 + bj * 16 + 4 * fq), s = *(const GAS f32x4*)(sinT + t * 32 + bj * 16 + 4 * fq);
                                 const f32x4 x1 = v[bj][0], x2 = v[bj][1];
                                 v[bj][0] = x1 * c - x2 * s; v[bj][1] = x2 * c + x1 * s;
                             }
                         }
                     }
-                    bf16_t* dst;
+                    GAS bf16_t* dst;
                     if (isq) dst = Q + (size_t)row * 512 + (pn - 3) * 256 + wc * 64;
                     else {
                         const int rc = row - 16384;
@@ -102,10 +104,10 @@
                     for (int bj = 0; bj < 2; ++bj)
 #pragma unroll
                         for (int n = 0; n < 2; ++n) { u32x2 w; w.x = cvt_pk_bf16(v[bj][n][0], v[bj][n][1]); w.y = cvt_pk_bf16(v[bj][n][2], v[bj][n][3]);
-                            *(u32x2*)(dst + 32 * bj + 16 * n + 4 * fq) = w; }
+                            *(GAS u32x2*)(dst + 32 * bj + 16 * n + 4 * fq) = w; }
                 }
         } else {
-            bf16_t* base; int ld, colt, act;
+            GAS bf16_t* base; int ld, colt, act;
             if (pn < 3) { base = PCONV; ld = 768; colt = pn * 256; act = 0; }
             else if (pn < 8) { base = PSG; ld = 512; colt = (pn - 6) * 256; act = 1; }
             else { base = PG; ld = 3072; colt = (pn - 8) * 256; act = 2; }
@@ -113,17 +115,17 @@
 #pragma unroll
             for (int ai = 0; ai < 2; ++ai)
 #pragma unroll
-                for (int m = 0; m < 4; ++m) { bf16_t* rowp = base + (size_t)(row0 + ai * HALF + m * 16) * ld + col0;
+                for (int m = 0; m < 4; ++m) { GAS bf16_t* rowp = base + (size_t)(row0 + ai * HALF + m * 16) * ld + col0;
 #pragma unroll
                     for (int bj = 0; bj < 2; ++bj) { const f32x4 v0 = act4(acc[ai][bj][m][0], act), v1 = act4(acc[ai][bj][m][1], act);
                         u32x4 w; w.x = cvt_pk_bf16(v0[0], v0[1]); w.y = cvt_pk_bf16(v0[2], v0[3]); w.z = cvt_pk_bf16(v1[0], v1[1]); w.w = cvt_pk_bf16(v1[2], v1[3]);
-                        *(u32x4*)(rowp + bj * HALF) = w; } }
+                        *(GAS u32x4*)(rowp + bj * HALF) = w; } }
         }
     }
 };
 template <int MODE> struct EpiMerge {
     static constexpr bool PERM = true, AFTER_DRAIN = false;
-    const bf16_t* PG; int goff; float* zf; bf16_t* z;
+    const GAS bf16_t* PG; int goff; GAS float* zf; GAS bf16_t* z;
     __device__ __forceinline__ void operator()(const f32x4 (&acc)[2][2][4][2], const Unit& u, int wr, int wc, int fr, int fq) const {
         const int row0 = u.pm * BM + wr * 64 + fr, col0 = u.pn * BM + wc * 32 + 8 * fq;
 #pragma unroll
@@ -132,19 +134,19 @@
             for (int m = 0; m < 4; ++m) { const size_t row = (size_t)(row0 + ai * HALF + m * 16);
 #pragma unroll
                 for (int bj = 0; bj < 2; ++bj) { const int col = col0 + bj * HALF;
-                    const u32x4 gw = *(const u32x4*)(PG + row * 3072 + goff + col);
+                    const u32x4 gw = *(const GAS u32x4*)(PG + row * 3072 + goff + col);
                     f32x4 v0 = acc[ai][bj][m][0] * (f32x4){bf_lo(gw.x), bf_hi(gw.x), bf_lo(gw.y), bf_hi(gw.y)};
                     f32x4 v1 = acc[ai][bj][m][1] * (f32x4){bf_lo(gw.z), bf_hi(gw.z), bf_lo(gw.w), bf_hi(gw.w)};
-                    float* zp = zf + row * 1024 + col;
-                    if (MODE >= 1) { v0 = v0 + *(const f32x4*)zp; v1 = v1 + *(const f32x4*)(zp + 4); }
-                    if (MODE <= 1) { *(f32x4*)zp = v0; *(f32x4*)(zp + 4) = v1; }
+                    GAS float* zp = zf + row * 1024 + col;
+                    if (MODE >= 1) { v0 = v0 + *(const GAS f32x4*)zp; v1 = v1 + *(const GAS f32x4*)(zp + 4); }
+                    if (MODE <= 1) { *(GAS f32x4*)zp = v0; *(GAS f32x4*)(zp + 4) = v1; }
                     else { u32x4 w; w.x = cvt_pk_bf16(v0[0], v0[1]); w.y = cvt_pk_bf16(v0[2], v0[3]); w.z = cvt_pk_bf16(v1[0], v1[1]); w.w = cvt_pk_bf16(v1[2], v1[3]);
-                        *(u32x4*)(z + row * 1024 + col) = w; } } }
+                        *(GAS u32x4*)(z + row * 1024 + col) = w; } } }
     }
 };
 struct EpiResid {
     static constexpr bool PERM = false, AFTER_DRAIN = false;
-    float* xlat; float* xctx; const float* modl; int gidx;
+    GAS float* xlat; GAS float* xctx; const GAS float* modl; int gidx;
     __device__ __forceinline__ void operator()(const f32x4 (&acc)[2][2][4][2], const Unit& u, int wr, int wc, int fr, int fq) const {
         const int row0 = u.pm * BM + wr * 64 + fr, col0 = u.pn * BM + wc * 32 + 4 * fq;
         const bool latent = u.pm < 64; const int src = latent ? (u.pm >> 5) : 2;
@@ -152,21 +154,21 @@
 #pragma unroll
         for (int bj = 0; bj < 2; ++bj)
 #pragma unroll
-            for (int n = 0; n < 2; ++n) gt[bj][n] = *(const f32x4*)(modl + src * 6144 + gidx * 1024 + col0 + bj * HALF + n * 16);
+            for (int n = 0; n < 2; ++n) gt[bj][n] = *(const GAS f32x4*)(modl + src * 6144 + gidx * 1024 + col0 + bj * HALF + n * 16);
 #pragma unroll
         for (int ai = 0; ai < 2; ++ai)
 #pragma unroll
             for (int m = 0; m < 4; ++m) { const int row = row0 + ai * HALF + m * 16;
-                float* xp = (latent ? xlat + (size_t)row * 1024 : xctx + (size_t)(row - 16384) * 1024) + col0;
+                GAS float* xp = (latent ? xlat + (size_t)row * 1024 : xctx + (size_t)(row - 16384) * 1024) + col0;
 #pragma unroll
                 for (int bj = 0; bj < 2; ++bj)
 #pragma unroll
-                    for (int n = 0; n < 2; ++n) { float* p = xp + bj * HALF + n * 16; *(f32x4*)p = *(const f32x4*)p + gt[bj][n] * acc[ai][bj][m][n]; } }
+                    for (int n = 0; n < 2; ++n) { GAS float* p = xp + bj * HALF + n * 16; *(GAS f32x4*)p = *(const GAS f32x4*)p + gt[bj][n] * acc[ai][bj][m][n]; } }
     }
 };
 struct EpiSwiGLU {
     static constexpr bool PERM = true, AFTER_DRAIN = false;
-    bf16_t* HFF;
+    GAS bf16_t* HFF;
     __device__ __forceinline__ void operator()(const f32x4 (&acc)[2][2][4][2], const Unit& u, int wr, int wc, int fr, int fq) const {
         const int row0 = u.pm * BM + wr * 64 + fr, col0 = u.pn * HALF + wc * 32 + 8 * fq;
 #pragma unroll
@@ -178,7 +180,7 @@
 #pragma unroll
                 for (int j = 0; j < 4; ++j) { h0[j] = a0[j] * sigmoid_f(a0[j]) * b0[j]; h1[j] = a1[j] * sigmoid_f(a1[j]) * b1[j]; }
                 u32x4 w; w.x = cvt_pk_bf16(h0[0], h0[1]); w.y = cvt_pk_bf16(h0[2], h0[3]); w.z = cvt_pk_bf16(h1[0], h1[1]); w.w = cvt_pk_bf16(h1[2], h1[3]);
-                *(u32x4*)(HFF + row * 2816 + col0) = w; }
+                *(GAS u32x4*)(HFF + row * 2816 + col0) = w; }
     }
 };
 template <class Epi, class Sched, bool ALIGN_EPI = false, bool SP2 = false>
@@ -520,10 +522,20 @@
 #undef WAIT_BAR
 }
 #define LAS __attribute__((address_space(3)))
+#define INP(i) ((const GAS float*)a.in[i])
 typedef unsigned short bf16;
 typedef unsigned v4u __attribute__((ext_vector_type(4)));
 typedef unsigned v2u __attribute__((ext_vector_type(2)));
 typedef float f32x4 __attribute__((ext_vector_type(4)));
+#ifndef DUP_S
+#define DUP_S -1
+#endif
+#ifndef DUP_ATT
+#define DUP_ATT 1
+#endif
+#ifndef DUP_SG
+#define DUP_SG 1
+#endif
 #ifndef MK_MULTI
 #define MK_MULTI 0
 #endif
@@ -554,9 +566,9 @@
     const int q = nn - 768, tile = q >> 8, p = q & 255, bj = p >> 7, wc = (p >> 5) & 3, fq = (p >> 3) & 3, n = (p >> 2) & 1, j = p & 3;
     return 768 + tile * 256 + wc * 64 + 32 * bj + 16 * n + 4 * fq + j;
 }
-template <int MODE> __device__ __forceinline__ void transpose_item(const float* W, const float* W3, int K, int N, bf16* WT, LAS float* scr, int item, int nblk, int lane) {
+template <int MODE> __device__ __forceinline__ void transpose_item(const GAS float* W, const GAS float* W3, int K, int N, GAS bf16* WT, LAS float* scr, int item, int nblk, int lane) {
     const int kb = item / nblk, nb = item % nblk, k0 = 64 * kb, n0 = 32 * nb, nn = n0 + (lane & 31);
-    const float* src;
+    const GAS float* src;
     if (MODE == 0) src = W + nn;
     else if (MODE == 1) src = W + inproj_src_col(nn);
     else { const int tile = nn >> 8, p = nn & 255; src = ((p >> 7) ? W3 : W) + 128 * tile + (p & 127); }
@@ -567,9 +579,81 @@
 #pragma unroll
     for (int j = 0; j < 4; ++j) { const int n = (lane >> 3) + 8 * j; const LAS float* s = scr + (8 * c) * 33 + n;
         v4u o; o.x = pk2(s[0 * 33], s[1 * 33]); o.y = pk2(s[2 * 33], s[3 * 33]); o.z = pk2(s[4 * 33], s[5 * 33]); o.w = pk2(s[6 * 33], s[7 * 33]);
-        *(v4u*)(WT + (size_t)(n0 + n) * K + k0 + 8 * c) = o; }
+        *(GAS v4u*)(WT + (size_t)(n0 + n) * K + k0 + 8 * c) = o; }
     asm volatile("s_waitcnt lgkmcnt(0)" ::: "memory");
 }
+typedef GAS unsigned gu32;
+#define RLX_AGENT __ATOMIC_RELAXED, __HIP_MEMORY_SCOPE_AGENT
+#define XB_TMO      128
+#define XB_XCNT(j)  (256  + 64 * (j))
+#define XB_XSUB(j)  (1280 + 64 * (j))
+#define XB_XGEN(j)  (2304 + 64 * (j))
+#define XB_TOP      3328
+#define XB_TOPGEN   3392
+#define XCD_BAR_WORDS 3456
+#define XB_SPIN_CAP (1u << 18)
+
+__device__ __forceinline__ unsigned xb_ld(unsigned* p)              { return __hip_atomic_load(p, __ATOMIC_RELAXED, __HIP_MEMORY_SCOPE_AGENT); }
+__device__ __forceinline__ unsigned xb_add(unsigned* p, unsigned v) { return __hip_atomic_fetch_add(p, v, __ATOMIC_RELAXED, __HIP_MEMORY_SCOPE_AGENT); }
+__device__ __forceinline__ unsigned xb_xcc_id() { return (unsigned)__builtin_amdgcn_s_getreg((3 << 11) | 20) & 0xFu; }
+#define XB_SPIN(cond, bar) do { unsigned _sp = 0; while (cond) { __builtin_amdgcn_s_sleep(1); \
+    if ((++_sp & 255u) == 0u) { if (xb_ld(&(bar)[XB_TMO])) break; if (_sp > XB_SPIN_CAP) { atomicAdd(&(bar)[XB_TMO], 1u); break; } } } } while (0)
+
+struct XcdBarrier {
+    unsigned* bar; unsigned x;
+    volatile LAS unsigned* st;
+};
+
+__device__ __forceinline__ XcdBarrier xcd_barrier_post(unsigned* bar, volatile LAS unsigned* st) {
+    XcdBarrier b; b.bar = bar; b.x = xb_xcc_id(); b.st = st;
+    if (threadIdx.x == 0) (void)xb_add(&bar[XB_XCNT(b.x)], 1u);
+    return b;
+}
+__device__ __forceinline__ void xcd_barrier_complete(unsigned* bar, unsigned x, unsigned& nloc, unsigned& nx) {
+    const unsigned G = gridDim.x * gridDim.y * gridDim.z;
+    unsigned sum, cnt, mine, sp = 0u;
+    for (;;) {
+        sum = 0u; cnt = 0u; mine = 0u;
+#pragma unroll
+        for (unsigned j = 0; j < 16; ++j) { const unsigned c = xb_ld(&bar[XB_XCNT(j)]); sum += c; cnt += (c > 0u) ? 1u : 0u; mine = (j == x) ? c : mine; }
+        if (sum == G) break;
+        __builtin_amdgcn_s_sleep(1);
+        if ((++sp & 255u) == 0u) { if (xb_ld(&bar[XB_TMO])) break; if (sp > XB_SPIN_CAP) { atomicAdd(&bar[XB_TMO], 1u); break; } }
+    }
+    nloc = mine > 0u ? mine : 1u; nx = cnt > 0u ? cnt : 1u;
+}
+
+__device__ __forceinline__ void xcd_barrier(const XcdBarrier& b) {
+    asm volatile("s_waitcnt vmcnt(0)" ::: "memory");
+    __syncthreads();
+    if (threadIdx.x == 0) {
+        unsigned* bar = b.bar;
+        __builtin_amdgcn_s_waitcnt(0);
+        unsigned nloc = b.st[0], nx = b.st[1];
+        if (nloc == 0u) { xcd_barrier_complete(bar, b.x, nloc, nx); b.st[0] = nloc; b.st[1] = nx; }
+        const unsigned old = xb_add(&bar[XB_XSUB(b.x)], 1u);
+        const unsigned gen = old / nloc;
+        if (old + 1u == (gen + 1u) * nloc) {
+            __builtin_amdgcn_fence(__ATOMIC_RELEASE, "agent");
+            asm volatile("s_waitcnt vmcnt(0)" ::: "memory");
+            const unsigned og = xb_add(&bar[XB_TOP], 1u);
+            const unsigned tg = og / nx;
+            if (og + 1u == (tg + 1u) * nx) xb_add(&bar[XB_TOPGEN], 1u);
+            else XB_SPIN(xb_ld(&bar[XB_TOPGEN]) == tg, bar);
+            __builtin_amdgcn_fence(__ATOMIC_ACQUIRE, "agent");
+            xb_add(&bar[XB_XGEN(b.x)], 1u);
+            asm volatile("s_waitcnt vmcnt(0)" ::: "memory");
+        } else {
+            XB_SPIN(xb_ld(&bar[XB_XGEN(b.x)]) == gen, bar);
+            __builtin_amdgcn_fence(__ATOMIC_ACQUIRE, "agent");
+            asm volatile("s_waitcnt vmcnt(0)" ::: "memory");
+        }
+    }
+    __syncthreads();
+}
+
+constexpr size_t WS_BAR = 512 * 1024, BAR_BYTES = 16384;
+constexpr int LDS_BARST = 131072 + 64;
 struct Args { const float* in[22]; float* out; unsigned char* ws; int ph_lo, ph_hi; };
 
 __global__ void __launch_bounds__(NTHREADS, 2) fwd_kernel(Args a) {
@@ -578,51 +662,57 @@
     int tid_ = threadIdx.x; asm volatile("" : "+v"(tid_)); const int tid = tid_, lane = tid & 63, wave = __builtin_amdgcn_readfirstlane(tid >> 6); \
     int bx = blockIdx.x, G = gridDim.x; asm volatile("" : "+s"(bx), "+s"(G)); const int vcu = (G % 8 == 0) ? (bx % 8) * (G / 8) + bx / 8 : bx; (void)vcu; (void)tid; \
     const int gw = bx * NWAVES + wave, NGW = G * NWAVES; (void)gw; (void)NGW; (void)lane; \
-    unsigned char* ws = a.ws; asm volatile("" : "+s"(ws)); \
-    float* const modv = (float*)(ws + WS_MOD); float* const cosT = (float*)(ws + WS_COS); float* const sinT = (float*)(ws + WS_SIN); float* const xctx = (float*)(ws + WS_CTX); \
-    bf16* const Wb = (bf16*)(ws + WS_W); bf16* const H = (bf16*)(ws + WS_H); bf16* const Qb = (bf16*)(ws + WS_Q); bf16* const Kb = (bf16*)(ws + WS_K); bf16* const Vb = (bf16*)(ws + WS_V); \
-    bf16* const ZA = (bf16*)(ws + WS_ZA); bf16* const ZB = (bf16*)(ws + WS_ZB); bf16* const ZC = (bf16*)(ws + WS_ZC); float* const ZF = (float*)(ws + WS_ZF); \
-    bf16* const PCONV = (bf16*)(ws + WS_P + P_CONV); bf16* const PSG = (bf16*)(ws + WS_P + P_SG); bf16* const PG = (bf16*)(ws + WS_P + P_G); bf16* const HFF = (bf16*)(ws + WS_P); \
-    bf16* const Zb = H; float* const xlat = a.out; LAS unsigned char* const ldsl = (LAS unsigned char*)lds; \
+    GAS unsigned char* wsr_ = (GAS unsigned char*)a.ws; asm volatile("" : "+s"(wsr_)); GAS unsigned char* const ws = (GAS unsigned char*)wsr_; \
+    GAS float* const modv = (GAS float*)(ws + WS_MOD); GAS float* const cosT = (GAS float*)(ws + WS_COS); GAS float* const sinT = (GAS float*)(ws + WS_SIN); GAS float* const xctx = (GAS float*)(ws + WS_CTX); \
+    GAS bf16* const Wb = (GAS bf16*)(ws + WS_W); GAS bf16* const H = (GAS bf16*)(ws + WS_H); GAS bf16* const Qb = (GAS bf16*)(ws + WS_Q); GAS bf16* const Kb = (GAS bf16*)(ws + WS_K); GAS bf16* const Vb = (GAS bf16*)(ws + WS_V); \
+    GAS bf16* const ZA = (GAS bf16*)(ws + WS_ZA); GAS bf16* const ZB = (GAS bf16*)(ws + WS_ZB); GAS bf16* const ZC = (GAS bf16*)(ws + WS_ZC); GAS float* const ZF = (GAS float*)(ws + WS_ZF); \
+    GAS bf16* const PCONV = (GAS bf16*)(ws + WS_P + P_CONV); GAS bf16* const PSG = (GAS bf16*)(ws + WS_P + P_SG); GAS bf16* const PG = (GAS bf16*)(ws + WS_P + P_G); GAS bf16* const HFF = (GAS bf16*)(ws + WS_P); \
+    GAS bf16* const Zb = H; GAS float* const xlat = (GAS float*)a.out; LAS unsigned char* const ldsl = (LAS unsigned char*)lds; \
     (void)modv; (void)cosT; (void)sinT; (void)xctx; (void)Wb; (void)Qb; (void)Kb; (void)Vb; (void)ZA; (void)ZB; (void)ZC; (void)ZF; (void)PCONV; (void)PSG; (void)PG; (void)HFF; (void)Zb; (void)xlat; (void)ldsl; \
-    const int l = (ph - 1) >> 3; const bool last = (l == DEPTH - 1); const float* const modl = modv + (size_t)l * 3 * NMODW; const int Mrows = last ? ML : MT; (void)modl; (void)Mrows; (void)last;
+    const int l = (ph - 1) >> 3; const bool last = (l == DEPTH - 1); const GAS float* const modl = modv + (size_t)l * 3 * NMODW; const int Mrows = last ? ML : MT; (void)modl; (void)Mrows; (void)last;
 
 #define CONVERT_WEIGHTS(l) do { \
         LAS float* scr = (LAS float*)ldsl + wave * (64 * 33); \
         for (int it = gw; it < 7808; it += NGW) { int r = it; \
-            if (r < 2560) { transpose_item<1>(a.in[7] + (size_t)(l) * 1024 * INW, nullptr, 1024, INW, Wb + WO_IN, scr, r, 160, lane); continue; } r -= 2560; \
-            if (r < 128) { transpose_item<0>(a.in[14] + (size_t)(l) * 256 * 1024, nullptr, 256, 1024, Wb + WO_A, scr, r, 32, lane); continue; } r -= 128; \
-            if (r < 256) { transpose_item<0>(a.in[15] + (size_t)(l) * 512 * 1024, nullptr, 512, 1024, Wb + WO_B, scr, r, 32, lane); continue; } r -= 256; \
-            if (r < 128) { transpose_item<0>(a.in[16] + (size_t)(l) * 256 * 1024, nullptr, 256, 1024, Wb + WO_C, scr, r, 32, lane); continue; } r -= 128; \
-            if (r < 512) { transpose_item<0>(a.in[17] + (size_t)(l) * 1024 * 1024, nullptr, 1024, 1024, Wb + WO_O, scr, r, 32, lane); continue; } r -= 512; \
-            if (r < 2816) { transpose_item<2>(a.in[19] + (size_t)(l) * 1024 * DFF, a.in[20] + (size_t)(l) * 1024 * DFF, 1024, DFF, Wb + WO_13, scr, r, 176, lane); continue; } r -= 2816; \
-            transpose_item<0>(a.in[21] + (size_t)(l) * DFF * 1024, nullptr, DFF, 1024, Wb + WO_2, scr, r, 32, lane); } \
+            if (r < 2560) { transpose_item<1>(INP(7) + (size_t)(l) * 1024 * INW, nullptr, 1024, INW, Wb + WO_IN, scr, r, 160, lane); continue; } r -= 2560; \
+            if (r < 128) { transpose_item<0>(INP(14) + (size_t)(l) * 256 * 1024, nullptr, 256, 1024, Wb + WO_A, scr, r, 32, lane); continue; } r -= 128; \
+            if (r < 256) { transpose_item<0>(INP(15) + (size_t)(l) * 512 * 1024, nullptr, 512, 1024, Wb + WO_B, scr, r, 32, lane); continue; } r -= 256; \
+            if (r < 128) { transpose_item<0>(INP(16) + (size_t)(l) * 256 * 1024, nullptr, 256, 1024, Wb + WO_C, scr, r, 32, lane); continue; } r -= 128; \
+            if (r < 512) { transpose_item<0>(INP(17) + (size_t)(l) * 1024 * 1024, nullptr, 1024, 1024, Wb + WO_O, scr, r, 32, lane); continue; } r -= 512; \
+            if (r < 2816) { transpose_item<2>(INP(19) + (size_t)(l) * 1024 * DFF, INP(20) + (size_t)(l) * 1024 * DFF, 1024, DFF, Wb + WO_13, scr, r, 176, lane); continue; } r -= 2816; \
+            transpose_item<0>(INP(21) + (size_t)(l) * DFF * 1024, nullptr, DFF, 1024, Wb + WO_2, scr, r, 32, lane); } \
         __syncthreads(); } while (0)
 
 #define NORM_ROWS(normw, modl, shidx, scidx, nrows) do { \
-        for (int r = gw; r < (nrows); r += NGW) { const bool latent = r < ML; const float* xrow = latent ? xlat + (size_t)r * 1024 : xctx + (size_t)(r - ML) * 1024; \
-            const int src = latent ? (r >> 13) : 2; const float* shp = (modl) + src * NMODW + (shidx) * 1024; const float* scp = (modl) + src * NMODW + (scidx) * 1024; \
+        for (int r = gw; r < (nrows); r += NGW) { const bool latent = r < ML; const GAS float* xrow = latent ? xlat + (size_t)r * 1024 : xctx + (size_t)(r - ML) * 1024; \
+            const int src = latent ? (r >> 13) : 2; const GAS float* shp = (modl) + src * NMODW + (shidx) * 1024; const GAS float* scp = (modl) + src * NMODW + (scidx) * 1024; \
             f32x4 v[4]; float ss = 0.f; \
-            _Pragma("unroll") for (int j = 0; j < 4; ++j) { v[j] = *((const f32x4*)xrow + lane + 64 * j); ss += (v[j][0] * v[j][0] + v[j][1] * v[j][1]) + (v[j][2] * v[j][2] + v[j][3] * v[j][3]); } \
+            _Pragma("unroll") for (int j = 0; j < 4; ++j) { v[j] = *((const GAS f32x4*)xrow + lane + 64 * j); ss += (v[j][0] * v[j][0] + v[j][1] * v[j][1]) + (v[j][2] * v[j][2] + v[j][3] * v[j][3]); } \
             const float rinv = 1.0f / sqrtf(wave_sum(ss) * (1.0f / 1024.0f) + 1e-6f); \
-            _Pragma("unroll") for (int j = 0; j < 4; ++j) { const f32x4 gg = *((const f32x4*)(normw) + lane + 64 * j), s4 = *((const f32x4*)scp + lane + 64 * j), h4 = *((const f32x4*)shp + lane + 64 * j); \
-                const f32x4 o = v[j] * rinv * gg * (s4 + 1.0f) + h4; v2u w; w.x = pk2(o[0], o[1]); w.y = pk2(o[2], o[3]); *((v2u*)(H + (size_t)r * 1024) + lane + 64 * j) = w; } } } while (0)
-
+            _Pragma("unroll") for (int j = 0; j < 4; ++j) { const f32x4 gg = *((const GAS f32x4*)(normw) + lane + 64 * j), s4 = *((const GAS f32x4*)scp + lane + 64 * j), h4 = *((const GAS f32x4*)shp + lane + 64 * j); \
+                const f32x4 o = v[j] * rinv * gg * (s4 + 1.0f) + h4; v2u w; w.x = pk2(o[0], o[1]); w.y = pk2(o[2], o[3]); *((GAS v2u*)(H + (size_t)r * 1024) + lane + 64 * j) = w; } } } while (0)
+
+    const bool fused_ = (a.ph_hi - a.ph_lo) > 1;
+    { volatile LAS unsigned* st_ = (volatile LAS unsigned*)((LAS unsigned char*)lds + LDS_BARST); if (threadIdx.x == 0) { st_[0] = 0u; st_[1] = 0u; } __syncthreads(); }
+    XcdBarrier bar; bar.bar = (unsigned*)(a.ws + WS_BAR); bar.x = 0; bar.st = (volatile LAS unsigned*)((LAS unsigned char*)lds + LDS_BARST);
+    if (fused_) bar = xcd_barrier_post((unsigned*)(a.ws + WS_BAR), (volatile LAS unsigned*)((LAS unsigned char*)lds + LDS_BARST));
     for (int ph = a.ph_lo; ph < a.ph_hi; ++ph) {
+      const int nrep_ = (DUP_S >= 0 && ((ph == 0 && DUP_S == 8) || (ph >= 1 && ((ph - 1) & 7) == DUP_S))) ? 2 : 1;
+      for (int rep_ = 0; rep_ < nrep_; ++rep_) {
         if (ph == 0) { PTRS();
             if (bx < 96) {
                 LAS float* sil = (LAS float*)ldsl + 8 * 64 * 33; LAS float* red = sil + 3072;
-                for (int i = tid; i < 3072; i += NTHREADS) { const int src = i >> 10, k = i & 1023; const float v = src < 2 ? a.in[1][src * 1024 + k] : a.in[3][k]; sil[i] = v / (1.0f + expf(-v)); }
+                for (int i = tid; i < 3072; i += NTHREADS) { const int src = i >> 10, k = i & 1023; const float v = src < 2 ? INP(1)[src * 1024 + k] : INP(3)[k]; sil[i] = v / (1.0f + expf(-v)); }
                 __syncthreads();
                 const int j0 = bx * 256, l = j0 / NMODW, jj = j0 % NMODW;
-                const float* Wm = a.in[4] + (size_t)l * 1024 * NMODW + jj + 4 * lane;
+                const GAS float* Wm = INP(4) + (size_t)l * 1024 * NMODW + jj + 4 * lane;
                 f32x4 a0 = {0.f, 0.f, 0.f, 0.f}, a1 = a0, a2 = a0;
 #pragma unroll 8
-                for (int k = wave * 128; k < wave * 128 + 128; ++k) { const f32x4 w = *(const f32x4*)(Wm + (size_t)k * NMODW); a0 += w * sil[k]; a1 += w * sil[1024 + k]; a2 += w * sil[2048 + k]; }
+                for (int k = wave * 128; k < wave * 128 + 128; ++k) { const f32x4 w = *(const GAS f32x4*)(Wm + (size_t)k * NMODW); a0 += w * sil[k]; a1 += w * sil[1024 + k]; a2 += w * sil[2048 + k]; }
 #pragma unroll
                 for (int j = 0; j < 4; ++j) { red[(wave * 3 + 0) * 256 + 4 * lane + j] = a0[j]; red[(wave * 3 + 1) * 256 + 4 * lane + j] = a1[j]; red[(wave * 3 + 2) * 256 + 4 * lane + j] = a2[j]; }
                 __syncthreads();
-                for (int i = tid; i < 768; i += NTHREADS) { const int src = i >> 8, ci = i & 255; float s = a.in[5][l * NMODW + jj + ci];
+                for (int i = tid; i < 768; i += NTHREADS) { const int src = i >> 8, ci = i & 255; float s = INP(5)[l * NMODW + jj + ci];
 #pragma unroll
                     for (int w = 0; w < 8; ++w) s += red[(w * 3 + src) * 256 + ci];
                     modv[(l * 3 + src) * NMODW + jj + ci] = s; }
@@ -630,9 +720,9 @@
             }
             CONVERT_WEIGHTS(0);
             { const int gt = bx * NTHREADS + tid, NT_ = G * NTHREADS;
-              const f32x4* x4 = (const f32x4*)a.in[0]; f32x4* o4 = (f32x4*)xlat;
+              const GAS f32x4* x4 = (const GAS f32x4*)INP(0); GAS f32x4* o4 = (GAS f32x4*)xlat;
               for (int i = gt; i < ML * 1024 / 4; i += NT_) o4[i] = x4[i];
-              const f32x4* c4 = (const f32x4*)a.in[2]; f32x4* oc4 = (f32x4*)xctx;
+              const GAS f32x4* c4 = (const GAS f32x4*)INP(2); GAS f32x4* oc4 = (GAS f32x4*)xctx;
               for (int i = gt; i < MC * 1024 / 4; i += NT_) oc4[i] = c4[i];
               for (int i = gt; i < 8192 * 32; i += NT_) { const int t = i >> 5, ax = (i >> 4) & 1, f = i & 15; const float pos = (float)(ax ? (t & 63) : (t >> 6));
                   const float invf = powf(10000.0f, -(float)(2 * f) / 32.0f); const float ang = pos * invf; cosT[i] = cosf(ang); sinT[i] = sinf(ang); } }
@@ -640,43 +730,46 @@
             const int s = (ph - 1) & 7;
             if (s == 0) { PTRS();
                 if (l > 0) CONVERT_WEIGHTS(l);
-                NORM_ROWS(a.in[6] + l * 1024, modl, 0, 1, MT);
+                NORM_ROWS(INP(6) + l * 1024, modl, 0, 1, MT);
             } else if (s == 1) { PTRS();
-                pg8::Gemm g{H, Wb + WO_IN, MT, INW, 1024}; pg8::StaticOrder S; S.init(MT, INW, G, bx);
-                pg8::EpiInProj E{PCONV, Qb, Kb, Vb, PSG, PG, a.in[8] + l * 64, a.in[9] + l * 64, cosT, sinT};
+                pg8::Gemm g{(const pg8::bf16_t*)H, (const pg8::bf16_t*)(Wb + WO_IN), MT, INW, 1024}; pg8::StaticOrder S; S.init(MT, INW, G, bx);
+                pg8::EpiInProj E{PCONV, Qb, Kb, Vb, PSG, PG, INP(8) + l * 64, INP(9) + l * 64, cosT, sinT};
                 pg8::gemm_phase<pg8::EpiInProj, pg8::StaticOrder, true, true>(ldsl, g, S, E);
             } else if (s == 2) { PTRS();
+                for (int ra_ = 0; ra_ < DUP_ATT; ++ra_) {
                 const int upb = (512 + G - 1) / G;
                 for (int i = 0; i < upb; ++i) { const int uid = vcu * upb + i; if (uid >= 512) break;
                     const int bhk = uid >> 7, rem = uid & 127, hg = rem >> 5, qb = rem & 31, b = bhk >> 1, h = (bhk & 1) * 4 + hg;
                     attn_body::attn_unit<8>((long)b * 8192 + qb * 256, h, (long)b * 8448, 132, (const attn_body::bf16*)Qb, (const attn_body::bf16*)Kb, (const attn_body::bf16*)Vb, (attn_body::bf16*)ZB, (char*)lds); }
                 if (!last) for (int uid = vcu; uid < 16; uid += G) { const int b = uid >> 3, h = uid & 7;
                     attn_body::attn_unit<8>((long)ML + b * 256, h, (long)b * 8448 + 8192, 4, (const attn_body::bf16*)Qb, (const attn_body::bf16*)Kb, (const attn_body::bf16*)Vb, (attn_body::bf16*)ZB, (char*)lds); }
+                }
                 __syncthreads();
-                { const float* cw = a.in[10] + l * 768 + 4 * lane; const f32x4 w0 = *(const f32x4*)cw, w1 = *(const f32x4*)(cw + 256), w2 = *(const f32x4*)(cw + 512);
+                for (int rs_ = 0; rs_ < DUP_SG; ++rs_) {
+                { const GAS float* cw = INP(10) + l * 768 + 4 * lane; const f32x4 w0 = *(const GAS f32x4*)cw, w1 = *(const GAS f32x4*)(cw + 256), w2 = *(const GAS f32x4*)(cw + 512);
                   for (int r = gw; r < Mrows; r += NGW) { const bool latent = r < ML; const int pos = latent ? (r & 8191) : ((r - ML) & 255), len = latent ? 8192 : 256;
-                      const bf16* p = PCONV + (size_t)r * 768 + 4 * lane;
-                      const v2u ab = *(const v2u*)p, c0 = *(const v2u*)(p + 256), x0 = *(const v2u*)(p + 512);
+                      const GAS bf16* p = PCONV + (size_t)r * 768 + 4 * lane;
+                      const v2u ab = *(const GAS v2u*)p, c0 = *(const GAS v2u*)(p + 256), x0 = *(const GAS v2u*)(p + 512);
                       v2u cm = {0u, 0u}, xm = cm, cp = cm, xp = cm;
-                      if (pos > 0) { cm = *(const v2u*)(p - 768 + 256); xm = *(const v2u*)(p - 768 + 512); }
-                      if (pos < len - 1) { cp = *(const v2u*)(p + 768 + 256); xp = *(const v2u*)(p + 768 + 512); }
+                      if (pos > 0) { cm = *(const GAS v2u*)(p - 768 + 256); xm = *(const GAS v2u*)(p - 768 + 512); }
+                      if (pos < len - 1) { cp = *(const GAS v2u*)(p + 768 + 256); xp = *(const GAS v2u*)(p + 768 + 512); }
                       const f32x4 pm = {bflo(cm.x) * bflo(xm.x), bfhi(cm.x) * bfhi(xm.x), bflo(cm.y) * bflo(xm.y), bfhi(cm.y) * bfhi(xm.y)};
                       const f32x4 p0 = {bflo(c0.x) * bflo(x0.x), bfhi(c0.x) * bfhi(x0.x), bflo(c0.y) * bflo(x0.y), bfhi(c0.y) * bfhi(x0.y)};
                       const f32x4 pp = {bflo(cp.x) * bflo(xp.x), bfhi(cp.x) * bfhi(xp.x), bflo(cp.y) * bflo(xp.y), bfhi(cp.y) * bfhi(xp.y)};
                       const f32x4 av = {bflo(ab.x), bfhi(ab.x), bflo(ab.y), bfhi(ab.y)};
                       const f32x4 o = av * (w0 * pm + w1 * p0 + w2 * pp);
-                      v2u w; w.x = pk2(o[0], o[1]); w.y = pk2(o[2], o[3]); *(v2u*)(ZA + (size_t)r * 256 + 4 * lane) = w; } }
+                      v2u w; w.x = pk2(o[0], o[1]); w.y = pk2(o[2], o[3]); *(GAS v2u*)(ZA + (size_t)r * 256 + 4 * lane) = w; } }
                 { LAS float* Wl = (LAS float*)ldsl; LAS float* Vl = Wl + 128 * 129;
                   const int nitems = (Mrows / 128) * 4;
                   for (int item = bx; item < nitems; item += G) { const int chunk = item >> 2, g = item & 3, rb = chunk * 128;
-                      for (int i = 0; i < 16; ++i) { const int srow = 16 * wave + i; const v2u raw = *(const v2u*)(PSG + (size_t)(rb + srow) * 512 + 256 + 4 * lane);
+                      for (int i = 0; i < 16; ++i) { const int srow = 16 * wave + i; const v2u raw = *(const GAS v2u*)(PSG + (size_t)(rb + srow) * 512 + 256 + 4 * lane);
                           const f32x4 f = {bflo(raw.x), bfhi(raw.x), bflo(raw.y), bfhi(raw.y)};
                           const float ss = wave_sum((f[0] * f[0] + f[1] * f[1]) + (f[2] * f[2] + f[3] * f[3])); const float rinv = 1.0f / sqrtf(ss * (1.0f / 256.0f) + 1e-6f);
-                          if ((lane >> 4) == g) { const int d = 4 * (lane & 15); const f32x4 gn = *(const f32x4*)(a.in[11] + l * 256 + g * 64 + d);
+                          if ((lane >> 4) == g) { const int d = 4 * (lane & 15); const f32x4 gn = *(const GAS f32x4*)(INP(11) + l * 256 + g * 64 + d);
                               *(LAS f32x4*)(Vl + srow * 64 + d) = f * rinv * gn; } }
-                      const float* Wg = a.in[12] + (size_t)(l * 4 + g) * 128 * 128;
-#pragma unroll
-                      for (int i = 0; i < 8; ++i) { const int idx = tid * 4 + i * 2048, t = idx >> 7, s0 = idx & 127; const f32x4 w = *(const f32x4*)(Wg + idx);
+                      const GAS float* Wg = INP(12) + (size_t)(l * 4 + g) * 128 * 128;
+#pragma unroll
+                      for (int i = 0; i < 8; ++i) { const int idx = tid * 4 + i * 2048, t = idx >> 7, s0 = idx & 127; const f32x4 w = *(const GAS f32x4*)(Wg + idx);
                           Wl[t * 129 + s0] = w[0]; Wl[t * 129 + s0 + 1] = w[1]; Wl[t * 129 + s0 + 2] = w[2]; Wl[t * 129 + s0 + 3] = w[3]; }
                       __syncthreads();
                       const int t = tid >> 2, dq = tid & 3;
@@ -685,35 +778,37 @@
                       for (int s2 = 0; s2 < 128; ++s2) { const float w = Wl[t * 129 + s2];
 #pragma unroll
                           for (int q = 0; q < 4; ++q) ac[q] += w * *(const LAS f32x4*)(Vl + s2 * 64 + dq * 16 + 4 * q); }
-                      const float bias = a.in[13][(l * 4 + g) * 128 + t];
+                      const float bias = INP(13)[(l * 4 + g) * 128 + t];
                       const size_t row = (size_t)(rb + t);
-                      const v4u u0 = *(const v4u*)(PSG + row * 512 + g * 64 + dq * 16), u1 = *(const v4u*)(PSG + row * 512 + g * 64 + dq * 16 + 8);
+                      const v4u u0 = *(const GAS v4u*)(PSG + row * 512 + g * 64 + dq * 16), u1 = *(const GAS v4u*)(PSG + row * 512 + g * 64 + dq * 16 + 8);
                       v4u o0, o1;
                       o0.x = pk2(bflo(u0.x) * (ac[0][0] + bias), bfhi(u0.x) * (ac[0][1] + bias)); o0.y = pk2(bflo(u0.y) * (ac[0][2] + bias), bfhi(u0.y) * (ac[0][3] + bias));
                       o0.z = pk2(bflo(u0.z) * (ac[1][0] + bias), bfhi(u0.z) * (ac[1][1] + bias)); o0.w = pk2(bflo(u0.w) * (ac[1][2] + bias), bfhi(u0.w) * (ac[1][3] + bias));
                       o1.x = pk2(bflo(u1.x) * (ac[2][0] + bias), bfhi(u1.x) * (ac[2][1] + bias)); o1.y = pk2(bflo(u1.y) * (ac[2][2] + bias), bfhi(u1.y) * (ac[2][3] + bias));
                       o1.z = pk2(bflo(u1.z) * (ac[3][0] + bias), bfhi(u1.z) * (ac[3][1] + bias)); o1.w = pk2(bflo(u1.w) * (ac[3][2] + bias), bfhi(u1.w) * (ac[3][3] + bias));
-                      *(v4u*)(ZC + row * 256 + g * 64 + dq * 16) = o0; *(v4u*)(ZC + row * 256 + g * 64 + dq * 16 + 8) = o1;
+                      *(GAS v4u*)(ZC + row * 256 + g * 64 + dq * 16) = o0; *(GAS v4u*)(ZC + row * 256 + g * 64 + dq * 16 + 8) = o1;
                       __syncthreads(); } }
+                }
             } else if (s == 3) { PTRS();
                 pg8::StaticOrder S; S.init(Mrows, 1024, G, bx);
-                { pg8::Gemm g{ZA, Wb + WO_A, Mrows, 1024, 256}; pg8::EpiMerge<0> E{PG, 0, ZF, Zb}; pg8::gemm_phase<pg8::EpiMerge<0>, pg8::StaticOrder, true, true>(ldsl, g, S, E); }
-                { pg8::Gemm g{ZB, Wb + WO_B, Mrows, 1024, 512}; pg8::EpiMerge<1> E{PG, 1024, ZF, Zb}; pg8::gemm_phase<pg8::EpiMerge<1>, pg8::StaticOrder, true, true>(ldsl, g, S, E); }
-                { pg8::Gemm g{ZC, Wb + WO_C, Mrows, 1024, 256}; pg8::EpiMerge<2> E{PG, 2048, ZF, Zb}; pg8::gemm_phase<pg8::EpiMerge<2>, pg8::StaticOrder, true, true>(ldsl, g, S, E); }
+                { pg8::Gemm g{(const pg8::bf16_t*)ZA, (const pg8::bf16_t*)(Wb + WO_A), Mrows, 1024, 256}; pg8::EpiMerge<0> E{PG, 0, ZF, Zb}; pg8::gemm_phase<pg8::EpiMerge<0>, pg8::StaticOrder, true, true>(ldsl, g, S, E); }
+                { pg8::Gemm g{(const pg8::bf16_t*)ZB, (const pg8::bf16_t*)(Wb + WO_B), Mrows, 1024, 512}; pg8::EpiMerge<1> E{PG, 1024, ZF, Zb}; pg8::gemm_phase<pg8::EpiMerge<1>, pg8::StaticOrder, true, true>(ldsl, g, S, E); }
+                { pg8::Gemm g{(const pg8::bf16_t*)ZC, (const pg8::bf16_t*)(Wb + WO_C), Mrows, 1024, 256}; pg8::EpiMerge<2> E{PG, 2048, ZF, Zb}; pg8::gemm_phase<pg8::EpiMerge<2>, pg8::StaticOrder, true, true>(ldsl, g, S, E); }
             } else if (s == 4) { PTRS();
-                pg8::Gemm g{Zb, Wb + WO_O, Mrows, 1024, 1024}; pg8::StaticOrder S; S.init(Mrows, 1024, G, bx);
+                pg8::Gemm g{(const pg8::bf16_t*)Zb, (const pg8::bf16_t*)(Wb + WO_O), Mrows, 1024, 1024}; pg8::StaticOrder S; S.init(Mrows, 1024, G, bx);
                 pg8::EpiResid E{xlat, xctx, modl, 2}; pg8::gemm_phase<pg8::EpiResid, pg8::StaticOrder, true, true>(ldsl, g, S, E);
             } else if (s == 5) { PTRS();
-                NORM_ROWS(a.in[18] + l * 1024, modl, 3, 4, Mrows);
+                NORM_ROWS(INP(18) + l * 1024, modl, 3, 4, Mrows);
             } else if (s == 6) { PTRS();
-                pg8::Gemm g{H, Wb + WO_13, Mrows, 2 * DFF, 1024}; pg8::StaticOrder S; S.init(Mrows, 2 * DFF, G, bx);
+                pg8::Gemm g{(const pg8::bf16_t*)H, (const pg8::bf16_t*)(Wb + WO_13), Mrows, 2 * DFF, 1024}; pg8::StaticOrder S; S.init(Mrows, 2 * DFF, G, bx);
                 pg8::EpiSwiGLU E{HFF}; pg8::gemm_phase<pg8::EpiSwiGLU, pg8::StaticOrder, true, true>(ldsl, g, S, E);
             } else { PTRS();
-                pg8::Gemm g{HFF, Wb + WO_2, Mrows, 1024, DFF}; pg8::StaticOrder S; S.init(Mrows, 1024, G, bx);
+                pg8::Gemm g{(const pg8::bf16_t*)HFF, (const pg8::bf16_t*)(Wb + WO_2), Mrows, 1024, DFF}; pg8::StaticOrder S; S.init(Mrows, 1024, G, bx);
                 pg8::EpiResid E{xlat, xctx, modl, 5}; pg8::gemm_phase<pg8::EpiResid, pg8::StaticOrder, true, true>(ldsl, g, S, E);
             }
         }
-        if (ph + 1 < a.ph_hi) { asm volatile("s_waitcnt vmcnt(0)" ::: "memory"); cg::this_grid().sync(); }
+      }
+        if (ph + 1 < a.ph_hi) { if (ph == 0) { asm volatile("s_waitcnt vmcnt(0)" ::: "memory"); cg::this_grid().sync(); } else { xcd_barrier(bar); if (DUP_S == 9) xcd_barrier(bar); } }
     }
 }
 
@@ -728,6 +823,7 @@
         grid = cus * per_cu; if (grid <= 0) grid = 256;
     }
     if (grid < 0) return;
+    (void)hipMemsetAsync((char*)d_ws + WS_BAR, 0, BAR_BYTES, stream);
     Args a{};
     for (int i = 0; i < 22; ++i) a.in[i] = (const float*)d_in[i];
     a.out = (float*)d_out; a.ws = (unsigned char*)d_ws;
```

Measured after the change: 4.871 ms. 12.3% less time.
